# Kernel optimization log

Measured on AMD Instinct MI355X. Metric: run time of the kernel, lower is better.

Reference implementation:

```python
"""One inference step of a 4-layer hybrid causal decoder trunk (no embedding, no head).

Layer pattern: even layers = [A: dilated sliding-window attention (LongNet mixture, QK-norm, NoPE) || B: Griffin RG-LRU]
sharing one combined input projection and one output projection; odd layers = [C: HGRN2 || D: GLA], same scheme.
Every layer: x += Mix(RMSNorm(x)); x += ConvFFN(RMSNorm(x)), ConvFFN = gated MLP with causal width-3 depthwise conv
on the gate branch before SiLU.

Inputs: x_prompt (BATCH, SEQ, D_MODEL); x_sample (DEC_BATCH, DEC_SEQ, D_MODEL);
  cache_attn_kv  (N_EVEN, DEC_BATCH, min(WINDOW_MAX, PAST_LEN), 2, H_A, DH_A)  last window rows of QK-normed K and V
  state_lru_conv (N_EVEN, DEC_BATCH, CONV_B-1, W_B)   last 3 pre-conv RG-LRU inputs
  state_lru_h    (N_EVEN, DEC_BATCH, W_B)             RG-LRU hidden state
  state_hgrn     (N_ODD, DEC_BATCH, H_C, DK_C, DV_C)  HGRN2 matrix state
  state_gla      (N_ODD, DEC_BATCH, H_D, DK_D, DV_D)  GLA matrix state
  state_ffn_conv (DEPTH, DEC_BATCH, CONV_F-1, D_FF)   last 2 up-projected gate rows of the ConvFFN
  followed by the weights.
Output tuple:
  y_prompt (BATCH, SEQ, D_MODEL), y_sample (DEC_BATCH, DEC_SEQ, D_MODEL),
  kv_prompt (N_EVEN, BATCH, min(WINDOW_MAX, SEQ), 2, H_A, DH_A), kv_sample (N_EVEN, DEC_BATCH, DEC_SEQ, 2, H_A, DH_A) [new rows],
  lru_conv_prompt (N_EVEN, BATCH, 3, W_B), lru_conv_sample (N_EVEN, DEC_BATCH, 3, W_B),
  lru_h_prompt (N_EVEN, BATCH, W_B), lru_h_sample (N_EVEN, DEC_BATCH, W_B),
  hgrn_prompt (N_ODD, BATCH, H_C, DK_C, DV_C), hgrn_sample (N_ODD, DEC_BATCH, H_C, DK_C, DV_C),
  gla_prompt (N_ODD, BATCH, H_D, DK_D, DV_D), gla_sample (N_ODD, DEC_BATCH, H_D, DK_D, DV_D),
  ffn_conv_prompt (DEPTH, BATCH, 2, D_FF), ffn_conv_sample (DEPTH, DEC_BATCH, 2, D_FF).
"""
import jax, jax.numpy as jnp
from jax import lax
import numpy as np

D_MODEL = 2048
BATCH = 2
SEQ = 4096
DEPTH = 4
DEC_BATCH = 8
DEC_SEQ = 8
PAST_LEN = 16384

N_EVEN = (DEPTH + 1) // 2
N_ODD = DEPTH // 2
EPS = 1e-6
NEG_BIG = -1e30

H_A = 8
DH_A = 128
W_A = H_A * DH_A
DILATED_GROUPS = ((128, 1), (512, 4), (2048, 16))
WINDOW_MAX = 2048
ATTN_BLOCK = 128

W_B = 1024
H_B = 8
BH_B = W_B // H_B
CONV_B = 4
LRU_C = 8.0

H_C = 8
DK_C = 128
DV_C = 128
KEY_C = H_C * DK_C
W_C = H_C * DV_C

H_D = 4
DK_D = 128
DV_D = 256
KEY_D = H_D * DK_D
W_D = H_D * DV_D
GATE_RANK = 16
GLA_TAU = 16.0
CHUNK = 64

D_FF = 5504
CONV_F = 3

IN_AB = 3 * W_A + 2 * W_B
MIX_AB = W_A + W_B
IN_CD = 2 * KEY_C + 2 * W_C + 2 * KEY_D + 2 * W_D + GATE_RANK
MIX_CD = W_C + W_D


F32 = jnp.float32


def rmsnorm(x, g):
    xf = x.astype(F32)
    y = xf * lax.rsqrt(jnp.mean(xf * xf, axis=-1, keepdims=True) + EPS)
    return (y * g.astype(F32)).astype(x.dtype)


def split_cols(z, sizes):
    idx = np.cumsum(sizes)[:-1].tolist()
    return jnp.split(z, idx, axis=-1)


def causal_dwconv(x, buf, w, b):
    width = w.shape[0]
    T = x.shape[1]
    xp = jnp.concatenate([buf.astype(x.dtype), x], axis=1)
    y = b
    for j in range(width):
        y = y + w[j] * xp[:, j:j + T]
    return y, xp[:, xp.shape[1] - (width - 1):]


def dilated_attn_prompt(q, k, v, window, dilation):
    Bb, S, H, Dh = q.shape
    n = window // dilation
    QB = ATTN_BLOCK
    span = dilation * QB
    Sp = -(-S // span) * span
    NB = Sp // span

    def split(t):
        t = jnp.pad(t, ((0, 0), (0, Sp - S), (0, 0), (0, 0)))
        t = t.reshape(Bb, NB, QB, dilation, H, Dh)
        return jnp.transpose(t, (0, 3, 1, 2, 4, 5))

    def with_prev(t):
        prev = jnp.pad(t, ((0, 0), (0, 0), (1, 0), (0, 0), (0, 0), (0, 0)))[:, :, :-1]
        return jnp.concatenate([prev, t], axis=3)

    qb = split(q)
    kb = with_prev(split(k))
    vb = with_prev(split(v))
    s = jnp.einsum('brnihd,brnjhd->brnhij', qb, kb).astype(F32) * (Dh ** -0.5)
    nb = jnp.arange(NB)[:, None, None]
    ii = jnp.arange(QB)[None, :, None]
    jj = jnp.arange(2 * QB)[None, None, :]
    rel = ii - jj + QB
    valid = (rel >= 0) & (rel <= n) & (nb * QB + jj - QB >= 0)
    s = jnp.where(valid[None, None, :, None], s, NEG_BIG)
    m = jnp.max(s, axis=-1, keepdims=True)
    pr = jnp.where(valid[None, None, :, None], jnp.exp(s - m), 0.0)
    den = jnp.sum(pr, axis=-1)
    o = jnp.einsum('brnhij,brnjhd->brnihd', pr, vb.astype(F32)) / jnp.swapaxes(den, 3, 4)[..., None]
    lse = jnp.swapaxes(m[..., 0] + jnp.log(den), 3, 4)
    o = jnp.transpose(o, (0, 2, 3, 1, 4, 5)).reshape(Bb, Sp, H, Dh)[:, :S]
    lse = jnp.transpose(lse, (0, 2, 3, 1, 4)).reshape(Bb, Sp, H)[:, :S]
    return o, lse


def dilated_attn_step(q, kc, vc, window, dilation, L):
    T = q.shape[1]
    Dh = q.shape[-1]
    n = window // dilation
    idx = L + jnp.arange(T)[:, None] - dilation * jnp.arange(n + 1)[None, :]
    valid = idx >= 0
    idx = jnp.maximum(idx, 0)
    kg = jnp.take(kc, idx, axis=1)
    vg = jnp.take(vc, idx, axis=1)
    s = jnp.einsum('bthd,btjhd->bthj', q, kg).astype(F32) * (Dh ** -0.5)
    s = jnp.where(valid[None, :, None, :], s, NEG_BIG)
    m = jnp.max(s, axis=-1, keepdims=True)
    pr = jnp.where(valid[None, :, None, :], jnp.exp(s - m), 0.0)
    den = jnp.sum(pr, axis=-1)
    o = jnp.einsum('bthj,btjhd->bthd', pr, vg.astype(F32)) / den[..., None]
    return o, m[..., 0] + jnp.log(den)


def combine_dilations(res):
    outs = jnp.stack([o for o, _ in res])
    w = jax.nn.softmax(jnp.stack([l for _, l in res]), axis=0)
    return jnp.sum(w[..., None] * outs, axis=0)


def _lin_combine(left, right):
    a_l, u_l = left
    a_r, u_r = right
    return a_l * a_r, a_r * u_l + u_r


def rg_lru(x, h0, wa, ba, wx, bx, lam):
    Bb, T, _ = x.shape
    xf = x.astype(F32)
    xh = xf.reshape(Bb, T, H_B, BH_B)
    r = jax.nn.sigmoid(jnp.einsum('bthi,hij->bthj', xh, wa.astype(F32)).reshape(Bb, T, W_B) + ba)
    ig = jax.nn.sigmoid(jnp.einsum('bthi,hij->bthj', xh, wx.astype(F32)).reshape(Bb, T, W_B) + bx)
    log_a = -LRU_C * r * jax.nn.softplus(-lam.astype(F32))
    a = jnp.exp(log_a)
    u = jnp.sqrt(-jnp.expm1(2.0 * log_a)) * (ig * xf)
    u = u.at[:, 0].add(a[:, 0] * h0.astype(F32))
    _, h = lax.associative_scan(_lin_combine, (a, u), axis=1)
    return h, h[:, -1]


def chunk_gla(q, k, v, lg, s0):
    Bb, T, H, K = q.shape
    V = v.shape[-1]
    c = min(CHUNK, T)
    Tp = -(-T // c) * c

    def to_chunks(t):
        t = jnp.pad(t.astype(F32), ((0, 0), (0, Tp - T), (0, 0), (0, 0)))
        return jnp.moveaxis(t.reshape(Bb, Tp // c, c, H, t.shape[-1]), 1, 0)

    tri = jnp.tril(jnp.ones((c, c), bool))[None, :, :, None, None]

    def step(S, inp):
        qc, kc, vc, gc = inp
        b = jnp.cumsum(gc, axis=1)
        o_inter = jnp.einsum('bthk,bhkv->bthv', qc * jnp.exp(b), S)
        diff = b[:, :, None] - b[:, None, :]
        decay = jnp.where(tri, jnp.exp(jnp.where(tri, diff, 0.0)), 0.0)
        A = jnp.einsum('bthk,bshk,btshk->bhts', qc, kc, decay)
        o_intra = jnp.einsum('bhts,bshv->bthv', A, vc)
        b_last = b[:, -1]
        kdec = kc * jnp.exp(b_last[:, None] - b)
        S_new = jnp.exp(b_last)[..., None] * S + jnp.einsum('bshk,bshv->bhkv', kdec, vc)
        return S_new, o_inter + o_intra

    s_T, o = lax.scan(step, s0.astype(F32), (to_chunks(q), to_chunks(k), to_chunks(v), to_chunks(lg)))
    o = jnp.moveaxis(o, 0, 1).reshape(Bb, Tp, H, V)[:, :T]
    return o, s_T


def mix_ab(hn, p, i, kv_buf, conv_buf, h0):
    Bb, T, _ = hn.shape
    q, k, v, xb, gb = split_cols(hn @ p['w_in_ab'][i], (W_A, W_A, W_A, W_B, W_B))
    q = rmsnorm(q.reshape(Bb, T, H_A, DH_A), p['q_norm'][i])
    k = rmsnorm(k.reshape(Bb, T, H_A, DH_A), p['k_norm'][i])
    v = v.reshape(Bb, T, H_A, DH_A)
    if kv_buf is None:
        res = [dilated_attn_prompt(q, k, v, w, d) for (w, d) in DILATED_GROUPS]
        new_kv = jnp.stack([k, v], axis=2)[:, T - min(WINDOW_MAX, T):]
    else:
        L = kv_buf.shape[1]
        kc = jnp.concatenate([kv_buf[:, :, 0].astype(k.dtype), k], axis=1)
        vc = jnp.concatenate([kv_buf[:, :, 1].astype(v.dtype), v], axis=1)
        res = [dilated_attn_step(q, kc, vc, w, d, L) for (w, d) in DILATED_GROUPS]
        new_kv = jnp.stack([k, v], axis=2)
    o_a = combine_dilations(res).reshape(Bb, T, W_A)
    xc, new_conv = causal_dwconv(xb, conv_buf, p['lru_conv_w'][i], p['lru_conv_b'][i])
    hs, h_last = rg_lru(xc, h0, p['lru_wa'][i], p['lru_ba'][i], p['lru_wx'][i], p['lru_bx'][i], p['lru_lambda'][i])
    o_b = hs * jax.nn.gelu(gb.astype(F32))
    y = jnp.concatenate([o_a, o_b], axis=-1).astype(hn.dtype) @ p['w_out_ab'][i]
    return y, new_kv, new_conv, h_last


def mix_cd(hn, p, i, lb, s_c0, s_d0):
    Bb, T, _ = hn.shape
    qc, fc, ic, gc, qd, kd, vd, rd, ad = split_cols(
        hn @ p['w_in_cd'][i], (KEY_C, KEY_C, W_C, W_C, KEY_D, KEY_D, W_D, W_D, GATE_RANK))
    zf = fc.astype(F32).reshape(Bb, T, H_C, DK_C)
    lbh = lb.reshape(H_C, DK_C)
    log_f = jnp.log(lbh + (1.0 - lbh) * jax.nn.sigmoid(zf))
    k_c = (1.0 - lbh) * jax.nn.sigmoid(-zf)
    o_c, s_c = chunk_gla(qc.reshape(Bb, T, H_C, DK_C), k_c, ic.reshape(Bb, T, H_C, DV_C), log_f, s_c0)
    o_c = rmsnorm(o_c, p['hgrn_norm'][i]) * jax.nn.silu(gc.astype(F32).reshape(Bb, T, H_C, DV_C))
    z_a = ad.astype(F32) @ p['gla_wg2'][i].astype(F32) + p['gla_bg'][i]
    log_alpha = (jax.nn.log_sigmoid(z_a) / GLA_TAU).reshape(Bb, T, H_D, DK_D)
    o_d, s_d = chunk_gla(qd.reshape(Bb, T, H_D, DK_D) * (DK_D ** -0.5), kd.reshape(Bb, T, H_D, DK_D),
                         vd.reshape(Bb, T, H_D, DV_D), log_alpha, s_d0)
    o_d = rmsnorm(o_d, p['gla_norm'][i]) * jax.nn.silu(rd.astype(F32).reshape(Bb, T, H_D, DV_D))
    y = jnp.concatenate([o_c.reshape(Bb, T, W_C), o_d.reshape(Bb, T, W_D)], axis=-1).astype(hn.dtype) @ p['w_out_cd'][i]
    return y, s_c, s_d


def conv_ffn(hn, p, layer, buf):
    g, u = split_cols(hn @ p['ffn_w_up'][layer], (D_FF, D_FF))
    gc, new_buf = causal_dwconv(g, buf, p['ffn_conv_w'][layer], p['ffn_conv_b'][layer])
    return (jax.nn.silu(gc) * u) @ p['ffn_w_down'][layer], new_buf


def run_trunk(x, p, st):
    Bb = x.shape[0]
    dt = x.dtype
    pr = jax.nn.softmax(p['hgrn_lb_logits'].astype(F32), axis=0)
    lower_bounds = jnp.cumsum(pr, axis=0) - pr[0]
    kvs, convs, hs, shg, sgl, ffs = [], [], [], [], [], []
    for layer in range(DEPTH):
        i = layer // 2
        hn = rmsnorm(x, p['norm_mix'][layer])
        if layer % 2 == 0:
            if st is None:
                kv_buf = None
                conv_buf = jnp.zeros((Bb, CONV_B - 1, W_B), dt)
                h0 = jnp.zeros((Bb, W_B), F32)
            else:
                kv_buf, conv_buf, h0 = st[0][i], st[1][i], st[2][i]
            y, n_kv, n_conv, n_h = mix_ab(hn, p, i, kv_buf, conv_buf, h0)
            kvs.append(n_kv)
            convs.append(n_conv)
            hs.append(n_h)
        else:
            if st is None:
                s_c0 = jnp.zeros((Bb, H_C, DK_C, DV_C), F32)
                s_d0 = jnp.zeros((Bb, H_D, DK_D, DV_D), F32)
            else:
                s_c0, s_d0 = st[3][i], st[4][i]
            y, n_c, n_d = mix_cd(hn, p, i, lower_bounds[i], s_c0, s_d0)
            shg.append(n_c)
            sgl.append(n_d)
        x = x + y.astype(dt)
        hn = rmsnorm(x, p['norm_ffn'][layer])
        fbuf = jnp.zeros((Bb, CONV_F - 1, D_FF), dt) if st is None else st[5][layer]
        y, n_f = conv_ffn(hn, p, layer, fbuf)
        ffs.append(n_f)
        x = x + y.astype(dt)
    return x, jnp.stack(kvs), jnp.stack(convs), jnp.stack(hs), jnp.stack(shg), jnp.stack(sgl), jnp.stack(ffs)


def setup_inputs(seed: int = 0) -> dict:
    key = jax.random.key(seed)
    ks = iter(jax.random.split(key, 48))

    def nrm(shape, scale):
        return scale * jax.random.normal(next(ks), shape, F32)

    l_a = min(WINDOW_MAX, PAST_LEN)
    a_init = jax.random.uniform(next(ks), (N_EVEN, W_B), F32, 0.9, 0.999)
    s = a_init ** (1.0 / LRU_C)
    lru_lambda = jnp.log(s) - jnp.log1p(-s)
    return {
        'x_prompt': nrm((BATCH, SEQ, D_MODEL), 1.0),
        'x_sample': nrm((DEC_BATCH, DEC_SEQ, D_MODEL), 1.0),
        'cache_attn_kv': nrm((N_EVEN, DEC_BATCH, l_a, 2, H_A, DH_A), 1.0),
        'state_lru_conv': nrm((N_EVEN, DEC_BATCH, CONV_B - 1, W_B), 1.0),
        'state_lru_h': nrm((N_EVEN, DEC_BATCH, W_B), 0.5),
        'state_hgrn': nrm((N_ODD, DEC_BATCH, H_C, DK_C, DV_C), 1.0),
        'state_gla': nrm((N_ODD, DEC_BATCH, H_D, DK_D, DV_D), 1.0),
        'state_ffn_conv': nrm((DEPTH, DEC_BATCH, CONV_F - 1, D_FF), 1.0),
        'norm_mix': 1.0 + nrm((DEPTH, D_MODEL), 0.02),
        'norm_ffn': 1.0 + nrm((DEPTH, D_MODEL), 0.02),
        'w_in_ab': nrm((N_EVEN, D_MODEL, IN_AB), D_MODEL ** -0.5),
        'q_norm': 1.0 + nrm((N_EVEN, DH_A), 0.02),
        'k_norm': 1.0 + nrm((N_EVEN, DH_A), 0.02),
        'lru_conv_w': nrm((N_EVEN, CONV_B, W_B), CONV_B ** -0.5),
        'lru_conv_b': nrm((N_EVEN, W_B), 0.01),
        'lru_wa': nrm((N_EVEN, H_B, BH_B, BH_B), BH_B ** -0.5),
        'lru_ba': nrm((N_EVEN, W_B), 0.01),
        'lru_wx': nrm((N_EVEN, H_B, BH_B, BH_B), BH_B ** -0.5),
        'lru_bx': nrm((N_EVEN, W_B), 0.01),
        'lru_lambda': lru_lambda,
        'w_out_ab': nrm((N_EVEN, MIX_AB, D_MODEL), MIX_AB ** -0.5),
        'w_in_cd': nrm((N_ODD, D_MODEL, IN_CD), D_MODEL ** -0.5),
        'hgrn_lb_logits': nrm((N_ODD, KEY_C), 1.0),
        'hgrn_norm': 1.0 + nrm((N_ODD, DV_C), 0.02),
        'gla_wg2': nrm((N_ODD, GATE_RANK, KEY_D), GATE_RANK ** -0.5),
        'gla_bg': nrm((N_ODD, KEY_D), 0.01),
        'gla_norm': 1.0 + nrm((N_ODD, DV_D), 0.02),
        'w_out_cd': nrm((N_ODD, MIX_CD, D_MODEL), MIX_CD ** -0.5),
        'ffn_w_up': nrm((DEPTH, D_MODEL, 2 * D_FF), D_MODEL ** -0.5),
        'ffn_conv_w': nrm((DEPTH, CONV_F, D_FF), CONV_F ** -0.5),
        'ffn_conv_b': nrm((DEPTH, D_FF), 0.01),
        'ffn_w_down': nrm((DEPTH, D_FF, D_MODEL), D_FF ** -0.5),
    }


def reference(x_prompt, x_sample, cache_attn_kv, state_lru_conv, state_lru_h, state_hgrn, state_gla,
              state_ffn_conv, norm_mix, norm_ffn, w_in_ab, q_norm, k_norm, lru_conv_w, lru_conv_b, lru_wa,
              lru_ba, lru_wx, lru_bx, lru_lambda, w_out_ab, w_in_cd, hgrn_lb_logits, hgrn_norm, gla_wg2, gla_bg,
              gla_norm, w_out_cd, ffn_w_up, ffn_conv_w, ffn_conv_b, ffn_w_down):
    p = {
        'norm_mix': norm_mix, 'norm_ffn': norm_ffn, 'w_in_ab': w_in_ab, 'q_norm': q_norm, 'k_norm': k_norm,
        'lru_conv_w': lru_conv_w, 'lru_conv_b': lru_conv_b, 'lru_wa': lru_wa, 'lru_ba': lru_ba,
        'lru_wx': lru_wx, 'lru_bx': lru_bx, 'lru_lambda': lru_lambda, 'w_out_ab': w_out_ab,
        'w_in_cd': w_in_cd, 'hgrn_lb_logits': hgrn_lb_logits, 'hgrn_norm': hgrn_norm, 'gla_wg2': gla_wg2,
        'gla_bg': gla_bg, 'gla_norm': gla_norm, 'w_out_cd': w_out_cd, 'ffn_w_up': ffn_w_up,
        'ffn_conv_w': ffn_conv_w, 'ffn_conv_b': ffn_conv_b, 'ffn_w_down': ffn_w_down,
    }
    y_prompt, p_kv, p_conv, p_h, p_hgrn, p_gla, p_ffn = run_trunk(x_prompt, p, None)
    st = (cache_attn_kv, state_lru_conv, state_lru_h, state_hgrn, state_gla, state_ffn_conv)
    y_sample, s_kv, s_conv, s_h, s_hgrn, s_gla, s_ffn = run_trunk(x_sample, p, st)
    return (y_prompt, y_sample, p_kv, s_kv, p_conv, s_conv, p_h, s_h, p_hgrn, s_hgrn, p_gla, s_gla, p_ffn, s_ffn)
```

## Files before the change

### kernel.hip

```cpp
#include <hip/hip_runtime.h>
namespace mk {
#define MK_LAS __attribute__((address_space(3)))
#define MK_GAS __attribute__((address_space(1)))
typedef unsigned short bf16_t;
typedef short bf16x8 __attribute__((ext_vector_type(8)));
typedef short s16x4 __attribute__((ext_vector_type(4)));
typedef float f32x4 __attribute__((ext_vector_type(4)));
typedef float f32x2 __attribute__((ext_vector_type(2)));
typedef unsigned u32x4 __attribute__((ext_vector_type(4)));
typedef unsigned u32x2 __attribute__((ext_vector_type(2)));

constexpr int D = 2048, NB = 2, SEQ = 4096, MP = NB * SEQ, SB = 8, ST = 8, MS = SB * ST, MT = MP + MS;
constexpr int HA = 8, DH = 128, WA = 1024, WB = 1024, HB_ = 8, LA = 2048;
constexpr int N_AB = 5120, N_CD = 7680, N_CD_SRC = 7184, N_CDZ = 7168, FF = 5504, N_UP = 2 * FF;
constexpr int HC = 8, HD_ = 4, DK = 128, DVC = 128, DVD = 256;
constexpr float EPS = 1e-6f;
constexpr int NCHUNK = SEQ / 64;
constexpr int ZC_QC = 0, ZC_KC = 1024, ZC_IC = 2048, ZC_GC = 3072, ZC_QD = 4096, ZC_KD = 4608, ZC_VD = 5120, ZC_RD = 6144;

constexpr size_t MiB = 1u << 20;
constexpr size_t WS_CTL = 0, CTL_BYTES = 1 * MiB;
constexpr size_t WS_WINAB = 1 * MiB, SZ_WINAB = (size_t)N_AB * D * 2;
constexpr size_t WS_WOUTAB = WS_WINAB + 2 * SZ_WINAB, SZ_WOUT = (size_t)D * D * 2;
constexpr size_t WS_WINCD = WS_WOUTAB + 2 * SZ_WOUT, SZ_WINCD = (size_t)N_CD * D * 2;
constexpr size_t WS_WOUTCD = WS_WINCD + 2 * SZ_WINCD;
constexpr size_t WS_WUP = WS_WOUTCD + 2 * SZ_WOUT, SZ_WUP = (size_t)N_UP * D * 2;
constexpr size_t WS_WDN = WS_WUP + 4 * SZ_WUP, SZ_WDN = (size_t)D * FF * 2;
constexpr size_t WS_WLRU = WS_WDN + 4 * SZ_WDN, SZ_WLRU = (size_t)2 * 8 * 2 * 128 * 128 * 2;
constexpr size_t WS_LB = WS_WLRU + SZ_WLRU;
constexpr size_t WS_XB16 = WS_LB + 64 * 1024;
constexpr size_t WS_Z = WS_XB16 + 33 * MiB;
constexpr size_t WS_LG = WS_Z + 112 * MiB;
constexpr size_t WS_SC = WS_LG + 48 * MiB;
constexpr size_t WS_MIX = WS_SC + 64 * MiB;
constexpr size_t WS_ZS = WS_MIX + 33 * MiB;
constexpr size_t WS_GUS = WS_ZS + 2 * MiB;
constexpr size_t WS_GHEAD = WS_GUS + 3 * MiB;
constexpr size_t WS_GTAIL = WS_GHEAD + 3 * MiB;
constexpr size_t WS_RSS = WS_GTAIL + 2 * MiB;
constexpr size_t RSS_P_FLOATS = (size_t)9 * MP * 8, RSS_S_FLOATS = (size_t)9 * MS * 128;
constexpr size_t WS_END = WS_RSS + 3 * MiB;
static_assert((RSS_P_FLOATS + RSS_S_FLOATS) * 4 <= 3 * MiB && (size_t)MT * FF * 2 <= 112 * MiB && (size_t)MP * N_CDZ * 2 <= 112 * MiB && (size_t)MT * D * 2 <= 33 * MiB, "ws map");
constexpr int CW_TMO = 0, CW_CODE = 1, CW_BAR = 4096, CW_Q = 8192;
constexpr int RING_BYTES = 131072, EPI_OFF = RING_BYTES, EPI_BYTES = 12288, MISC_OFF = EPI_OFF + EPI_BYTES, LDS_BYTES = 147456;
static_assert(MISC_OFF + 256 <= LDS_BYTES, "lds");

__device__ __forceinline__ unsigned f2bf(float f) { unsigned u = __builtin_bit_cast(unsigned, f); return (u + 0x7fffu + ((u >> 16) & 1u)) >> 16; }
__device__ __forceinline__ unsigned pk2(float lo, float hi) { return f2bf(lo) | (f2bf(hi) << 16); }
__device__ __forceinline__ float bf2f(unsigned short b) { return __builtin_bit_cast(float, ((unsigned)b) << 16); }
__device__ __forceinline__ float bflo(unsigned w) { return __builtin_bit_cast(float, w << 16); }
__device__ __forceinline__ float bfhi(unsigned w) { return __builtin_bit_cast(float, w & 0xffff0000u); }
__device__ __forceinline__ unsigned cvt_pk_bf16(float lo, float hi) { unsigned r; asm volatile("v_cvt_pk_bf16_f32 %0, %1, %2" : "=v"(r) : "v"(lo), "v"(hi)); return r; }
__device__ __forceinline__ float fast_exp2(float x) { return __builtin_amdgcn_exp2f(x); }
__device__ __forceinline__ float fast_exp(float x) { return __builtin_amdgcn_exp2f(x * 1.44269504089f); }
__device__ __forceinline__ float fast_rcp(float x) { return __builtin_amdgcn_rcpf(x); }
__device__ __forceinline__ float sigmoid_f(float x) { return fast_rcp(1.0f + fast_exp(-x)); }
__device__ __forceinline__ float silu_f(float x) { return x * sigmoid_f(x); }
__device__ __forceinline__ float gelu_tanh_f(float x) { const float u = 0.7978845608028654f * (x + 0.044715f * x * x * x); return x * sigmoid_f(2.0f * u); }
template <class T> __device__ __forceinline__ MK_GAS T* launder(T* p) { MK_GAS T* q = (MK_GAS T*)p; asm volatile("" : "+v"(q)); return q; }
template <class T> __device__ __forceinline__ MK_GAS T* launder(MK_GAS T* q) { asm volatile("" : "+v"(q)); return q; }
__device__ __forceinline__ int opaque_bid() { int b = (int)blockIdx.x; asm volatile("" : "+s"(b)); return b; }
__device__ __forceinline__ int lane_id() { int l; asm volatile("v_mbcnt_lo_u32_b32 %0, -1, 0\n\tv_mbcnt_hi_u32_b32 %0, -1, %0" : "=v"(l)); return l; }
__device__ __forceinline__ int opaque_tid(int wave) { int l; asm volatile("v_mbcnt_lo_u32_b32 %0, -1, 0\n\tv_mbcnt_hi_u32_b32 %0, -1, %0" : "=v"(l)); return wave * 64 + l; }
__device__ __forceinline__ float fast_rsq(float x) { return __builtin_amdgcn_rsqf(x); }
__device__ __forceinline__ float fast_sqrt(float x) { return __builtin_amdgcn_sqrtf(x); }
__device__ __forceinline__ float fast_ln(float x) { return 0.69314718056f * __builtin_amdgcn_logf(x); }
__device__ __forceinline__ float softplus_acc(float x) { if (x > 20.f) return x; const float e = fast_exp(x); const float ser = e * (1.0f + e * (-0.5f + e * (0.33333333f + e * (-0.25f + e * 0.2f)))); return e < 0.06f ? ser : fast_ln(1.0f + e); }
__device__ __forceinline__ float one_minus_exp(float x) { const float ser = -x * (1.0f + x * (0.5f + x * (0.16666667f + x * (0.041666668f + x * 0.0083333338f)))); return x > -0.3f ? ser : 1.0f - fast_exp(x); }
__device__ __forceinline__ float rss_p(const float* part, int row) { const f32x4 a = *(const f32x4*)(part + (size_t)row * 8), b = *(const f32x4*)(part + (size_t)row * 8 + 4); return ((a[0] + a[1]) + (a[2] + a[3])) + ((b[0] + b[1]) + (b[2] + b[3])); }
__device__ __forceinline__ float rss_s(const float* part, int row) { float s = 0.f; const f32x4* p = (const f32x4*)(part + (size_t)row * 128);
#pragma unroll 8
    for (int j = 0; j < 32; ++j) { const f32x4 a = p[j]; s += (a[0] + a[1]) + (a[2] + a[3]); } return s; }
__device__ __forceinline__ float bperm(int srclane, float v) { return __builtin_bit_cast(float, __builtin_amdgcn_ds_bpermute(srclane << 2, __builtin_bit_cast(int, v))); }
#define SHX(v, mask) bperm(lane ^ (mask), (v))
#define SHUP(v, d) bperm(lane >= (d) ? lane - (d) : lane, (v))
#define SHL(v, src) bperm((src), (v))
#define LDS_WAIT() asm volatile("s_waitcnt lgkmcnt(0)" ::: "memory")
#define VM_WAIT() asm volatile("s_waitcnt vmcnt(0)" ::: "memory")

#define XB_TMO      128
#define XB_XCNT(j)  (256  + 64 * (j))
#define XB_XSUB(j)  (1280 + 64 * (j))
#define XB_XGEN(j)  (2304 + 64 * (j))
#define XB_TOP      3328
#define XB_TOPGEN   3392
#define XCD_BAR_WORDS 3456
#define XB_SPIN_CAP (1u << 22)
__device__ __forceinline__ unsigned xb_ld(unsigned* p)              { return __hip_atomic_load(p, __ATOMIC_RELAXED, __HIP_MEMORY_SCOPE_AGENT); }
__device__ __forceinline__ unsigned xb_add(unsigned* p, unsigned v) { return __hip_atomic_fetch_add(p, v, __ATOMIC_RELAXED, __HIP_MEMORY_SCOPE_AGENT); }
__device__ __forceinline__ unsigned xb_xcc_id() { return (unsigned)__builtin_amdgcn_s_getreg((3 << 11) | 20) & 0xFu; }
#define XB_SPIN(cond, bar) do { unsigned _sp = 0; while (cond) { __builtin_amdgcn_s_sleep(1); \
    if ((++_sp & 255u) == 0u) { if (xb_ld(&(bar)[XB_TMO])) break; if (_sp > XB_SPIN_CAP) { atomicAdd(&(bar)[XB_TMO], 1u); break; } } } } while (0)
struct XcdBarrier { unsigned* bar; unsigned x; volatile MK_LAS unsigned* st; };
__device__ __forceinline__ XcdBarrier xcd_barrier_post(unsigned* bar, volatile MK_LAS unsigned* st, int wave) {
    XcdBarrier b; b.bar = bar; b.x = xb_xcc_id(); b.st = st;
    if (wave == 0 && lane_id() == 0) (void)xb_add(&bar[XB_XCNT(b.x)], 1u);
    return b;
}
__device__ __forceinline__ void xcd_barrier_complete(unsigned* bar, unsigned x, unsigned& nloc, unsigned& nx) {
    const unsigned G = gridDim.x * gridDim.y * gridDim.z;
    unsigned sum, cnt, mine, sp = 0u;
    for (;;) {
        sum = 0u; cnt = 0u; mine = 0u;
#pragma unroll
        for (unsigned j = 0; j < 16; ++j) { const unsigned c = xb_ld(&bar[XB_XCNT(j)]); sum += c; cnt += (c > 0u) ? 1u : 0u; mine = (j == x) ? c : mine; }
        if (sum == G) break;
        __builtin_amdgcn_s_sleep(1);
        if ((++sp & 255u) == 0u) { if (xb_ld(&bar[XB_TMO])) break; if (sp > XB_SPIN_CAP) { atomicAdd(&bar[XB_TMO], 1u); break; } }
    }
    nloc = mine > 0u ? mine : 1u; nx = cnt > 0u ? cnt : 1u;
}
__device__ __forceinline__ void xcd_barrier(const XcdBarrier& b, int wave) {
    asm volatile("s_waitcnt vmcnt(0)" ::: "memory");
    __syncthreads();
    if (wave == 0 && lane_id() == 0) {
        unsigned* bar = b.bar; unsigned bx = xb_xcc_id(); asm volatile("" : "+s"(bx));
        __builtin_amdgcn_s_waitcnt(0);
        unsigned nloc = b.st[0], nx = b.st[1];
        if (nloc == 0u) { xcd_barrier_complete(bar, bx, nloc, nx); b.st[0] = nloc; b.st[1] = nx; }
        const unsigned old = xb_add(&bar[XB_XSUB(bx)], 1u);
        const unsigned gen = old / nloc;
        if (old + 1u == (gen + 1u) * nloc) {
            __builtin_amdgcn_fence(__ATOMIC_RELEASE, "agent");
            asm volatile("s_waitcnt vmcnt(0)" ::: "memory");
            const unsigned og = xb_add(&bar[XB_TOP], 1u);
            const unsigned tg = og / nx;
            if (og + 1u == (tg + 1u) * nx) xb_add(&bar[XB_TOPGEN], 1u);
            else XB_SPIN(xb_ld(&bar[XB_TOPGEN]) == tg, bar);
            __builtin_amdgcn_fence(__ATOMIC_ACQUIRE, "agent");
            xb_add(&bar[XB_XGEN(bx)], 1u);
            asm volatile("s_waitcnt vmcnt(0)" ::: "memory");
        } else {
            XB_SPIN(xb_ld(&bar[XB_XGEN(bx)]) == gen, bar);
            __builtin_amdgcn_fence(__ATOMIC_ACQUIRE, "agent");
            asm volatile("s_waitcnt vmcnt(0)" ::: "memory");
        }
    }
    __syncthreads();
}

constexpr int BM = 256, BK = 64, HALF = 128, HTB = HALF * BK * 2, STAGE_BYTES = 8 * HTB, NXCD = 8, WGM = 8;
__host__ __device__ __forceinline__ int lds_byte(int r, int c) { const int st = (r >> 4) * 2 + (c >> 5), rr = r & 15, cc = c & 31, ob = rr * 64 + cc * 2; return st * 1024 + (ob ^ (((ob >> 9) & 1) << 5)); }
__host__ __device__ __forceinline__ void stage_rc(int b, int& R, int& C) { const int st = b / 1024, sb = b % 1024, swz = sb ^ (((sb >> 9) & 1) << 5); R = (st >> 1) * 16 + swz / 64; C = (st & 1) * 32 + (swz % 64) / 2; }
__host__ __device__ __forceinline__ int perm32(int rho) { const int n = rho >> 4, i = rho & 15; return 8 * (i >> 2) + 4 * n + (i & 3); }
struct Unit { int pm, pn; };
struct Gemm { const bf16_t* A; const bf16_t* Bt; int M, N, K; };
struct StaticOrder {
    int nM, nN, nwg, G, c;
    __device__ __forceinline__ void init(int M, int N, int G_, int c_) { nM = M / BM; nN = N / BM; nwg = nM * nN; G = G_; c = c_; }
    __device__ __forceinline__ bool next(int i, Unit& u) const {
        const long L = (long)i * G + c; if (L >= nwg) return false;
        int wgid = (int)L; { const int q = nwg / NXCD, r = nwg % NXCD, xcd = wgid % NXCD, off = wgid / NXCD; wgid = (xcd < r ? xcd * (q + 1) : r * (q + 1) + (xcd - r) * q) + off; }
        const int nig = WGM * nN, gid = wgid / nig, fm = gid * WGM, gsz = (nM - fm) < WGM ? (nM - fm) : WGM;
        u.pm = fm + ((wgid % nig) % gsz); u.pn = (wgid % nig) / gsz; return true;
    }
};
template <class Epi>
__device__ __forceinline__ void gemm_phase(MK_LAS unsigned char* lds, const Gemm g, const StaticOrder& S, const Epi& E, int wave_id) {
    const int tid = opaque_tid(wave_id), wid = wave_id, lane = tid & 63, wr = wid >> 2, wc = wid & 3, fr = lane & 15, fq = lane >> 4;
    const int K = g.K, nt = K / BK;
    unsigned voffA[2], voffB[2];
#pragma unroll
    for (int i = 0; i < 2; ++i) { int R, C; stage_rc(tid * 16 + i * 8192, R, C); const int Rb = Epi::PERM ? ((R & ~31) + perm32(R & 31)) : R;
        voffA[i] = (unsigned)(R * K + C) * 2u; voffB[i] = (unsigned)(Rb * K + C) * 2u; }
    const size_t kstep = (size_t)(BK * 2);
    const size_t hstep = (size_t)HALF * K * 2;
    const size_t tstep = 2 * hstep;
    const unsigned ldsw = (unsigned)wid * 1024u;
    const int aoff = lds_byte(wr * 64 + fr, fq * 8), boff = lds_byte(wc * 32 + fr, fq * 8);
#define PG8_SA(b, h) (((b) * 2 + (h)) * HTB)
#define PG8_SB(b, h) ((4 + (b) * 2 + (h)) * HTB)
#define PG8_STAGE(bufoff, gbase, voff) do { _Pragma("unroll") for (int _i = 0; _i < 2; ++_i) \
        __builtin_amdgcn_global_load_lds((const unsigned*)((const char*)(gbase) + (voff)[_i]), (MK_LAS unsigned*)(lds + (bufoff) + ldsw + _i * 8192), 16, 0, 0); } while (0)
#define PG8_LDA(dst, b, h) do { _Pragma("unroll") for (int m = 0; m < 4; ++m) _Pragma("unroll") for (int k = 0; k < 2; ++k) dst[m][k] = *(const MK_LAS bf16x8*)(lds + PG8_SA(b, h) + aoff + m * 2048 + k * 1024); } while (0)
#define PG8_LDB(dst, b, h) do { _Pragma("unroll") for (int n = 0; n < 2; ++n) _Pragma("unroll") for (int k = 0; k < 2; ++k) dst[n][k] = *(const MK_LAS bf16x8*)(lds + PG8_SB(b, h) + boff + n * 2048 + k * 1024); } while (0)
#define PG8_MMA(ai, bj, At, Bt) do { __builtin_amdgcn_s_setprio(1); _Pragma("unroll") for (int m = 0; m < 4; ++m) _Pragma("unroll") for (int n = 0; n < 2; ++n) _Pragma("unroll") for (int k = 0; k < 2; ++k) \
        acc[ai][bj][m][n] = __builtin_amdgcn_mfma_f32_16x16x32_bf16(Bt[n][k], At[m][k], acc[ai][bj][m][n], 0, 0, 0); __builtin_amdgcn_s_setprio(0); } while (0)
#define PG8_WAIT_V(n) asm volatile("s_waitcnt vmcnt(" #n ")" ::: "memory")
#define PG8_WAIT_L(n) asm volatile("s_waitcnt lgkmcnt(" #n ")" ::: "memory")
#define PG8_BAR __builtin_amdgcn_s_barrier()
#define PG8_SCHED __builtin_amdgcn_sched_barrier(0)
    Unit cur, nxt; int ui = 0;
    if (!S.next(0, cur)) return;
    f32x4 acc[2][2][4][2];
#pragma unroll
    for (int a = 0; a < 2; ++a)
#pragma unroll
        for (int b = 0; b < 2; ++b)
#pragma unroll
            for (int m = 0; m < 4; ++m)
#pragma unroll
                for (int n = 0; n < 2; ++n) acc[a][b][m][n] = (f32x4){0.f, 0.f, 0.f, 0.f};
    bf16x8 At[4][2], B0[2][2], B1[2][2];
    const char* cA = (const char*)g.A + (size_t)cur.pm * tstep; const char* cB = (const char*)g.Bt + (size_t)cur.pn * tstep;
    PG8_STAGE(PG8_SB(0, 0), cB, voffB); PG8_STAGE(PG8_SB(0, 1), cB + hstep, voffB); PG8_STAGE(PG8_SA(0, 0), cA, voffA); PG8_STAGE(PG8_SA(0, 1), cA + hstep, voffA);
    if (wr == 1) PG8_BAR;
    PG8_WAIT_V(2); PG8_BAR;
    PG8_STAGE(PG8_SB(1, 0), cB + kstep, voffB); PG8_STAGE(PG8_SA(1, 0), cA + kstep, voffA); PG8_STAGE(PG8_SB(1, 1), cB + hstep + kstep, voffB);
    PG8_WAIT_V(6); PG8_BAR;
    for (;;) {
        const bool has_next = S.next(ui + 1, nxt);
        const char* nA = has_next ? (const char*)g.A + (size_t)nxt.pm * tstep : cA; const char* nB = has_next ? (const char*)g.Bt + (size_t)nxt.pn * tstep : cB;
        for (int t = 0; t < nt; t += 2) {
            const bool last = (t == nt - 2);
            const char* a1 = cA + (size_t)(t + 1) * kstep;
            const char* a2 = last ? nA : cA + (size_t)(t + 2) * kstep; const char* b2 = last ? nB : cB + (size_t)(t + 2) * kstep;
            const char* a3 = a2 + kstep; const char* b3 = b2 + kstep;
            PG8_LDB(B0, 0, 0); PG8_LDB(B1, 0, 1); PG8_SCHED; PG8_LDA(At, 0, 0); PG8_STAGE(PG8_SA(1, 1), a1 + hstep, voffA);
            PG8_WAIT_V(8); PG8_WAIT_L(0); PG8_BAR; PG8_MMA(0, 0, At, B0); PG8_MMA(0, 1, At, B1); PG8_BAR; PG8_SCHED;
            PG8_LDA(At, 0, 1); PG8_STAGE(PG8_SB(0, 0), b2, voffB); PG8_STAGE(PG8_SB(0, 1), b2 + hstep, voffB); PG8_STAGE(PG8_SA(0, 0), a2, voffA);
            PG8_WAIT_V(8); PG8_WAIT_L(0); PG8_BAR; PG8_MMA(1, 0, At, B0); PG8_MMA(1, 1, At, B1); PG8_BAR; PG8_SCHED;
            PG8_LDB(B0, 1, 0); PG8_LDB(B1, 1, 1); PG8_SCHED; PG8_LDA(At, 1, 0); PG8_STAGE(PG8_SA(0, 1), a2 + hstep, voffA);
            PG8_WAIT_V(8); PG8_WAIT_L(0); PG8_BAR; PG8_MMA(0, 0, At, B0); PG8_MMA(0, 1, At, B1); PG8_BAR; PG8_SCHED;
            PG8_LDA(At, 1, 1); PG8_STAGE(PG8_SB(1, 0), b3, voffB); PG8_STAGE(PG8_SB(1, 1), b3 + hstep, voffB); PG8_STAGE(PG8_SA(1, 0), a3, voffA);
            PG8_WAIT_V(8); PG8_WAIT_L(0); PG8_BAR; PG8_MMA(1, 0, At, B0); PG8_MMA(1, 1, At, B1); PG8_BAR; PG8_SCHED;
        }
        if (wr == 0) PG8_BAR;
        E(acc, cur, wr, wc, fr, fq, lds + EPI_OFF);
        if (!has_next) break;
#pragma unroll
        for (int a = 0; a < 2; ++a)
#pragma unroll
            for (int b = 0; b < 2; ++b)
#pragma unroll
                for (int m = 0; m < 4; ++m)
#pragma unroll
                    for (int n = 0; n < 2; ++n) acc[a][b][m][n] = (f32x4){0.f, 0.f, 0.f, 0.f};
        cur = nxt; cA = nA; cB = nB; ++ui;
        if (wr == 1) PG8_BAR;
    }
    PG8_WAIT_V(0);
    PG8_BAR;
#undef PG8_SA
#undef PG8_SB
#undef PG8_STAGE
#undef PG8_LDA
#undef PG8_LDB
#undef PG8_MMA
#undef PG8_WAIT_V
#undef PG8_WAIT_L
#undef PG8_SCHED
}
}
namespace mk {
typedef f32x4 Acc[2][2][4][2];

struct EpiRes {
    static constexpr bool PERM = false;
    const float* base; float* xout; bf16_t* xb16; float* rssp;
    __device__ __forceinline__ void operator()(Acc& acc, const Unit& u, int wr, int wc, int fr, int fq, MK_LAS unsigned char* lds) const {
        asm volatile("" : "+v"(fr), "+v"(fq)); const int lane = fq * 16 + fr;
        const int row0 = u.pm * BM + wr * 64 + fr, col0 = u.pn * BM + wc * 32 + 4 * fq;
        MK_LAS float* P = (MK_LAS float*)lds;
#pragma unroll
        for (int ai = 0; ai < 2; ++ai)
#pragma unroll
            for (int m = 0; m < 4; ++m) { const int row = row0 + ai * HALF + m * 16; const unsigned off = (unsigned)row * D + col0; float ss = 0.f;
#pragma unroll
                for (int bj = 0; bj < 2; ++bj)
#pragma unroll
                    for (int n = 0; n < 2; ++n) { const unsigned o = off + bj * HALF + n * 16; const f32x4 v = acc[ai][bj][m][n] + *(const f32x4*)(base + o);
                        *(f32x4*)(xout + o) = v; u32x2 w; w.x = cvt_pk_bf16(v[0], v[1]); w.y = cvt_pk_bf16(v[2], v[3]); *(u32x2*)(xb16 + o) = w;
                        ss += (v[0] * v[0] + v[1] * v[1]) + (v[2] * v[2] + v[3] * v[3]); }
                ss += SHX(ss, 16); ss += SHX(ss, 32);
                if (fq == 0) P[(ai * HALF + wr * 64 + m * 16 + fr) * 4 + wc] = ss;
                asm volatile("" ::: "memory"); }
        LDS_WAIT(); __builtin_amdgcn_s_barrier(); asm volatile("" ::: "memory");
        if (fq == 0) {
#pragma unroll
            for (int ai = 0; ai < 2; ++ai)
#pragma unroll
                for (int m = 0; m < 4; ++m) if (((ai * 4 + m) >> 1) == wc) { const int rl = ai * HALF + wr * 64 + m * 16 + fr; const f32x4 p = *(const MK_LAS f32x4*)(P + rl * 4);
                    rssp[(unsigned)(u.pm * BM + rl) * 8 + u.pn] = (p[0] + p[1]) + (p[2] + p[3]); } }
    }
};

struct EpiInAB {
    static constexpr bool PERM = true;
    bf16_t* Z; const float* rss; const float* qn; const float* kn; float* kv_out; float* conv_out;
    __device__ __forceinline__ void operator()(Acc& acc, const Unit& u, int wr, int wc, int fr, int fq, MK_LAS unsigned char* lds) const {
        asm volatile("" : "+v"(fr), "+v"(fq)); const int lane = fq * 16 + fr;
        const int kind = u.pn >> 2; const int row0 = u.pm * BM + wr * 64 + fr; const int cw = (u.pn & 3) * 256 + wc * 32 + 8 * fq;
        MK_LAS float* P = (MK_LAS float*)lds;
#pragma unroll
        for (int ai = 0; ai < 2; ++ai)
#pragma unroll
            for (int m = 0; m < 4; ++m) { const float rs = fast_rsq(rss_p(rss, row0 + ai * HALF + m * 16) * (1.0f / D) + EPS);
#pragma unroll
                for (int bj = 0; bj < 2; ++bj) { acc[ai][bj][m][0] = acc[ai][bj][m][0] * rs; acc[ai][bj][m][1] = acc[ai][bj][m][1] * rs;
                    if (kind <= 1) { const f32x4 v = acc[ai][bj][m][0], x = acc[ai][bj][m][1]; float s = ((v[0] * v[0] + v[1] * v[1]) + (v[2] * v[2] + v[3] * v[3])) + ((x[0] * x[0] + x[1] * x[1]) + (x[2] * x[2] + x[3] * x[3]));
                        s += SHX(s, 16); s += SHX(s, 32);
                        if (fq == 0) P[((ai * HALF + wr * 64 + m * 16 + fr) * 2 + bj) * 4 + wc] = s; } }
                asm volatile("" ::: "memory"); }
        f32x4 g0 = (f32x4){1.f, 1.f, 1.f, 1.f}, g1 = g0;
        if (kind <= 1) { LDS_WAIT(); __builtin_amdgcn_s_barrier(); asm volatile("" ::: "memory");
            const float* gp = (kind == 0 ? qn : kn) + wc * 32 + 8 * fq; g0 = *(const f32x4*)gp; g1 = *(const f32x4*)(gp + 4); }
#pragma unroll
        for (int ai = 0; ai < 2; ++ai)
#pragma unroll
            for (int m = 0; m < 4; ++m) { const int row = row0 + ai * HALF + m * 16; const int t = row & (SEQ - 1), b = row >> 12;
#pragma unroll
                for (int bj = 0; bj < 2; ++bj) { f32x4 v0 = acc[ai][bj][m][0], v1 = acc[ai][bj][m][1];
                    if (kind <= 1) { const f32x4 p = *(const MK_LAS f32x4*)(P + ((ai * HALF + wr * 64 + m * 16 + fr) * 2 + bj) * 4);
                        const float hs = fast_rsq(((p[0] + p[1]) + (p[2] + p[3])) * (1.0f / DH) + EPS); v0 = v0 * hs * g0; v1 = v1 * hs * g1; }
                    u32x4 w; w.x = cvt_pk_bf16(v0[0], v0[1]); w.y = cvt_pk_bf16(v0[2], v0[3]); w.z = cvt_pk_bf16(v1[0], v1[1]); w.w = cvt_pk_bf16(v1[2], v1[3]);
                    *(u32x4*)(Z + (unsigned)row * N_AB + kind * 1024 + cw + bj * HALF) = w;
                    if ((kind == 1 || kind == 2) && t >= SEQ - LA) { float* o = kv_out + (((unsigned)b * LA + (t - (SEQ - LA))) * 2 + (kind - 1)) * WA + cw + bj * HALF; *(f32x4*)o = v0; *(f32x4*)(o + 4) = v1; }
                    if (kind == 3 && t >= SEQ - 3) { float* o = conv_out + ((unsigned)b * 3 + (t - (SEQ - 3))) * WB + cw + bj * HALF; *(f32x4*)o = v0; *(f32x4*)(o + 4) = v1; } }
                asm volatile("" ::: "memory"); }
    }
};

struct EpiInCD {
    static constexpr bool PERM = true;
    bf16_t* Z; const float* rss; const float* lb; const float* bg; float* lgc; float* lgd;
    __device__ __forceinline__ void operator()(Acc& acc, const Unit& u, int wr, int wc, int fr, int fq, MK_LAS unsigned char*) const {
        asm volatile("" : "+v"(fr), "+v"(fq));
        const int pn = u.pn; const int row0 = u.pm * BM + wr * 64 + fr; const int c8 = wc * 32 + 8 * fq;
        const int mode = (pn >= 4 && pn < 8) ? 1 : (pn >= 28 ? 2 : 0);
        const float sc = (pn == 16 || pn == 17) ? 0.08838834764831845f : 1.0f;
#pragma unroll
        for (int ai = 0; ai < 2; ++ai)
#pragma unroll
            for (int m = 0; m < 4; ++m) { const int row = row0 + ai * HALF + m * 16; const float rs = sc * fast_rsq(rss_p(rss, row) * (1.0f / D) + EPS);
#pragma unroll
                for (int bj = 0; bj < 2; ++bj) { f32x4 v0 = acc[ai][bj][m][0] * rs, v1 = acc[ai][bj][m][1] * rs; const int ct = c8 + bj * HALF;
                    if (mode == 1) { const int ck = (pn - 4) * 256 + ct; const f32x4 l0 = *(const f32x4*)(lb + ck), l1 = *(const f32x4*)(lb + ck + 4); f32x4 g0, g1;
#pragma unroll
                        for (int j = 0; j < 4; ++j) { const float s0 = sigmoid_f(v0[j]), s1 = sigmoid_f(v1[j]);
                            g0[j] = fmaxf(fast_ln(l0[j] + (1.0f - l0[j]) * s0), -60.0f); g1[j] = fmaxf(fast_ln(l1[j] + (1.0f - l1[j]) * s1), -60.0f);
                            v0[j] = (1.0f - l0[j]) * (1.0f - s0); v1[j] = (1.0f - l1[j]) * (1.0f - s1); }
                        float* o = lgc + (unsigned)row * 1024 + ck; *(f32x4*)o = g0; *(f32x4*)(o + 4) = g1; }
                    if (mode == 2) { const int ck = (pn - 28) * 256 + ct; const f32x4 b0 = *(const f32x4*)(bg + ck), b1 = *(const f32x4*)(bg + ck + 4); f32x4 g0, g1;
#pragma unroll
                        for (int j = 0; j < 4; ++j) { const float x0 = v0[j] + b0[j], x1 = v1[j] + b1[j];
                            g0[j] = (fminf(x0, 0.f) - fast_ln(1.0f + fast_exp(-fabsf(x0)))) * 0.0625f;
                            g1[j] = (fminf(x1, 0.f) - fast_ln(1.0f + fast_exp(-fabsf(x1)))) * 0.0625f; }
                        float* o = lgd + (unsigned)row * 512 + ck; *(f32x4*)o = g0; *(f32x4*)(o + 4) = g1; }
                    else { u32x4 w; w.x = cvt_pk_bf16(v0[0], v0[1]); w.y = cvt_pk_bf16(v0[2], v0[3]); w.z = cvt_pk_bf16(v1[0], v1[1]); w.w = cvt_pk_bf16(v1[2], v1[3]);
                        *(u32x4*)(Z + (unsigned)row * N_CDZ + pn * 256 + ct) = w; } } }
    }
};

struct EpiUp {
    static constexpr bool PERM = true;
    bf16_t* HB; const float* rss; const float* cw; const float* cb; float* ghead; float* gtail; float* ffn_out;
    __device__ __forceinline__ void operator()(Acc& acc, const Unit& u, int wr, int wc, int fr, int fq, MK_LAS unsigned char* lds) const {
        asm volatile("" : "+v"(fr), "+v"(fq));
        const int lane = fq * 16 + fr; const int row0 = u.pm * BM + wr * 64 + fr; const int c8 = wc * 32 + 8 * fq, cg = u.pn * 128 + c8;
        MK_LAS float* T = (MK_LAS float*)lds;
#pragma unroll
        for (int ai = 0; ai < 2; ++ai)
#pragma unroll
            for (int m = 0; m < 4; ++m) { const float rs = fast_rsq(rss_p(rss, row0 + ai * HALF + m * 16) * (1.0f / D) + EPS);
#pragma unroll
                for (int bj = 0; bj < 2; ++bj) { acc[ai][bj][m][0] = acc[ai][bj][m][0] * rs; acc[ai][bj][m][1] = acc[ai][bj][m][1] * rs; } }
        if (fr >= 14) {
#pragma unroll
            for (int ai = 0; ai < 2; ++ai) { MK_LAS float* t = T + ((2 * ai + wr) * 2 + (fr - 14)) * 128 + c8; *(MK_LAS f32x4*)t = acc[ai][0][3][0]; *(MK_LAS f32x4*)(t + 4) = acc[ai][0][3][1]; }
        }
        LDS_WAIT(); __builtin_amdgcn_s_barrier(); asm volatile("" ::: "memory");
        const int s1 = (lane & 48) | ((fr + 15) & 15), s2 = (lane & 48) | ((fr + 14) & 15);
        const bool first_tile = (u.pm & 15) == 0;
#pragma unroll
        for (int n = 0; n < 2; ++n) {
            const f32x4 w0 = *(const f32x4*)(cw + cg + 4 * n), w1 = *(const f32x4*)(cw + FF + cg + 4 * n), w2 = *(const f32x4*)(cw + 2 * FF + cg + 4 * n), bb = *(const f32x4*)(cb + cg + 4 * n);
#pragma unroll
            for (int ai = 0; ai < 2; ++ai) { const int grp = 2 * ai + wr; f32x4 prev1, prev2;
                if (grp == 0) { prev1 = (f32x4){0.f, 0.f, 0.f, 0.f}; prev2 = prev1; }
                else { const f32x4 r63 = *(const MK_LAS f32x4*)(T + ((grp - 1) * 2 + 1) * 128 + c8 + 4 * n), r62 = *(const MK_LAS f32x4*)(T + ((grp - 1) * 2 + 0) * 128 + c8 + 4 * n); prev1 = r63; prev2 = (fr == 0) ? r62 : r63; }
#pragma unroll
                for (int m = 0; m < 4; ++m) { const int row = row0 + ai * HALF + m * 16; const f32x4 x = acc[ai][0][m][n]; f32x4 r1, r2, hv;
#pragma unroll
                    for (int j = 0; j < 4; ++j) { r1[j] = SHL(x[j], s1); r2[j] = SHL(x[j], s2); }
                    const f32x4 p1 = (fr >= 1) ? r1 : prev1, p2 = (fr >= 2) ? r2 : prev2;
                    prev1 = r1; prev2 = r2;
                    const f32x4 gc = bb + w0 * p2 + w1 * p1 + w2 * x; const f32x4 uu = acc[ai][1][m][n];
#pragma unroll
                    for (int j = 0; j < 4; ++j) hv[j] = silu_f(gc[j]) * uu[j];
                    const bool deferred = (grp == 0) && (m == 0) && (fr < 2) && !first_tile;
                    if (!deferred) { u32x2 w; w.x = cvt_pk_bf16(hv[0], hv[1]); w.y = cvt_pk_bf16(hv[2], hv[3]); *(u32x2*)(HB + (unsigned)row * FF + cg + 4 * n) = w; }
                    else { float* o = ghead + ((unsigned)u.pm * 2 + fr) * (2 * FF) + cg + 4 * n; *(f32x4*)o = x; *(f32x4*)(o + FF) = uu; }
                    if (grp == 3 && m == 3 && fr >= 14) { *(f32x4*)(gtail + ((unsigned)u.pm * 2 + (fr - 14)) * FF + cg + 4 * n) = x;
                        if ((u.pm & 15) == 15) *(f32x4*)(ffn_out + ((unsigned)(u.pm >> 4) * 2 + (fr - 14)) * FF + cg + 4 * n) = x; }
                    asm volatile("" ::: "memory"); } } }
    }
};

template <int NT> struct SgLd { static constexpr int LDR = 16 * NT + 4, SLAB = 64 * LDR; };
template <int NT> __device__ __forceinline__ float sred4(const MK_LAS float* red, int row, int col) { constexpr int LDR = SgLd<NT>::LDR, SLAB = SgLd<NT>::SLAB; const MK_LAS float* p = red + row * LDR + col; return (p[0] + p[SLAB]) + (p[2 * SLAB] + p[3 * SLAB]); }
template <int NT> __device__ __forceinline__ void sgemm_tile(MK_LAS float* red, const bf16_t* A, const bf16_t* Bt, int K, int n0, int wave, int lane) {
    constexpr int LDR = SgLd<NT>::LDR, SLAB = SgLd<NT>::SLAB;
    f32x4 acc[4][NT];
#pragma unroll
    for (int a = 0; a < 4; ++a)
#pragma unroll
        for (int b = 0; b < NT; ++b) acc[a][b] = (f32x4){0.f, 0.f, 0.f, 0.f};
    const int fr = lane & 15, g = lane >> 4;
    const bf16_t* ap = A + (size_t)fr * K + 8 * g; const bf16_t* bp = Bt + (size_t)(n0 + fr) * K + 8 * g;
    for (int ks = wave; ks < K / 32; ks += 8) { bf16x8 a[4], b[NT];
#pragma unroll
        for (int mt = 0; mt < 4; ++mt) a[mt] = *(const bf16x8*)(ap + (size_t)(16 * mt) * K + 32 * ks);
#pragma unroll
        for (int nt = 0; nt < NT; ++nt) b[nt] = *(const bf16x8*)(bp + (size_t)(16 * nt) * K + 32 * ks);
#pragma unroll
        for (int mt = 0; mt < 4; ++mt)
#pragma unroll
            for (int nt = 0; nt < NT; ++nt) acc[mt][nt] = __builtin_amdgcn_mfma_f32_16x16x32_bf16(a[mt], b[nt], acc[mt][nt], 0, 0, 0); }
    MK_LAS float* slab = red + (wave & 3) * SLAB;
    if (wave < 4) {
#pragma unroll
        for (int mt = 0; mt < 4; ++mt)
#pragma unroll
            for (int nt = 0; nt < NT; ++nt)
#pragma unroll
                for (int e = 0; e < 4; ++e) slab[(16 * mt + 4 * g + e) * LDR + 16 * nt + fr] = acc[mt][nt][e]; }
    LDS_WAIT(); __syncthreads();
    if (wave >= 4) {
#pragma unroll
        for (int mt = 0; mt < 4; ++mt)
#pragma unroll
            for (int nt = 0; nt < NT; ++nt)
#pragma unroll
                for (int e = 0; e < 4; ++e) slab[(16 * mt + 4 * g + e) * LDR + 16 * nt + fr] += acc[mt][nt][e]; }
    LDS_WAIT(); __syncthreads();
}
}
namespace mk {
struct Args { const float* in[32]; float* out; unsigned char* ws; int nlayers; int pad; };
struct Frame {
    MK_LAS unsigned char* lds; unsigned* ctl; unsigned char* ws; float* out; const float* const* in;
    int tid, lane, wave, vcu, G;
};
constexpr size_t O_YP = 0, O_YS = O_YP + (size_t)MP * D, O_KVP = O_YS + (size_t)MS * D, O_KVS = O_KVP + (size_t)2 * NB * LA * 2 * WA, O_CONVP = O_KVS + (size_t)2 * SB * ST * 2 * WA,
    O_CONVS = O_CONVP + (size_t)2 * NB * 3 * WB, O_HP = O_CONVS + (size_t)2 * SB * 3 * WB, O_HS = O_HP + (size_t)2 * NB * WB, O_HGP = O_HS + (size_t)2 * SB * WB,
    O_HGS = O_HGP + (size_t)2 * NB * HC * DK * DVC, O_GLP = O_HGS + (size_t)2 * SB * HC * DK * DVC, O_GLS = O_GLP + (size_t)2 * NB * HD_ * DK * DVD, O_FFP = O_GLS + (size_t)2 * SB * HD_ * DK * DVD,
    O_FFS = O_FFP + (size_t)4 * NB * 2 * FF, O_END = O_FFS + (size_t)4 * SB * 2 * FF;
enum { I_XP = 0, I_XS, I_KV, I_SCONV, I_SH, I_SHG, I_SGL, I_SFF, I_NMIX, I_NFFN, I_WINAB, I_QN, I_KN, I_LCW, I_LCB, I_LWA, I_LBA, I_LWX, I_LBX, I_LLAM, I_WOUTAB, I_WINCD, I_LBL, I_HGN, I_WG2, I_BG, I_GLN, I_WOUTCD, I_WUP, I_FCW, I_FCB, I_WDN };

__device__ __forceinline__ float* rss_ptr(Frame& F, int idx) { return (float*)(F.ws + WS_RSS) + (size_t)idx * MP * 8; }
__device__ __forceinline__ float* rss_sptr(Frame& F, int idx) { return (float*)(F.ws + WS_RSS) + RSS_P_FLOATS + (size_t)idx * MS * 128; }
__device__ __forceinline__ float wave_sum(float v, int lane) {
#pragma unroll
    for (int o = 1; o < 64; o <<= 1) v += SHX(v, o);
    return v;
}
__device__ __forceinline__ int q_next(Frame& F, int q) {
    volatile MK_LAS int* slot = (volatile MK_LAS int*)(F.lds + MISC_OFF + 64);
    __syncthreads();
    if (F.tid == 0) *slot = (int)__hip_atomic_fetch_add(F.ctl + CW_Q + 64 * q, 1u, __ATOMIC_RELAXED, __HIP_MEMORY_SCOPE_AGENT);
    __syncthreads();
    return *slot;
}

__device__ __forceinline__ void p0_item(const float* W, int K, int ldw, int n_src0, bf16_t* WT, int n_dst0, int k0, const float* gain, MK_LAS float* scr, int lane) {
#pragma unroll 8
    for (int i = 0; i < 32; ++i) { const int kk = 2 * i + (lane >> 5); const float gv = gain ? gain[k0 + kk] : 1.0f; scr[kk * 33 + (lane & 31)] = W[(size_t)(k0 + kk) * ldw + n_src0 + (lane & 31)] * gv; }
    LDS_WAIT(); asm volatile("" ::: "memory");
    const int c = lane & 7;
#pragma unroll
    for (int j = 0; j < 4; ++j) { const int n = (lane >> 3) + 8 * j; const MK_LAS float* s = scr + (8 * c) * 33 + n;
        u32x4 o; o.x = pk2(s[0 * 33], s[1 * 33]); o.y = pk2(s[2 * 33], s[3 * 33]); o.z = pk2(s[4 * 33], s[5 * 33]); o.w = pk2(s[6 * 33], s[7 * 33]);
        *(u32x4*)(WT + (size_t)(n_dst0 + n) * K + k0 + 8 * c) = o; }
    LDS_WAIT(); asm volatile("" ::: "memory");
}
__device__ __forceinline__ void p0_prologue(Frame& F) {
    MK_LAS float* scr = (MK_LAS float*)(F.lds + F.wave * 16384);
    const int gw = F.vcu * 8 + F.wave, NGW = F.G * 8; const int lane = F.lane;
    constexpr int I_AB = 32 * 160, I_O = 32 * 64, I_CD = 32 * 224, I_UP = 32 * 344, I_DN = 86 * 64;
    constexpr int PER_PAIR = I_AB + I_O + I_CD + I_O, PER_LAYER = I_UP + I_DN, NITEMS = 2 * PER_PAIR + 4 * PER_LAYER;
    for (int it = gw; it < NITEMS; it += NGW) {
        int r = it;
        if (r < 2 * PER_PAIR) { const int i = r / PER_PAIR; r -= i * PER_PAIR;
            if (r < I_AB) { const int kb = r / 160, nb = r % 160; p0_item(F.in[I_WINAB] + (size_t)i * D * N_AB, D, N_AB, 32 * nb, (bf16_t*)(F.ws + WS_WINAB + i * SZ_WINAB), 32 * nb, 64 * kb, F.in[I_NMIX] + (2 * i) * D, scr, lane); continue; } r -= I_AB;
            if (r < I_O) { const int kb = r / 64, nb = r % 64; p0_item(F.in[I_WOUTAB] + (size_t)i * D * D, D, D, 32 * nb, (bf16_t*)(F.ws + WS_WOUTAB + i * SZ_WOUT), 32 * nb, 64 * kb, nullptr, scr, lane); continue; } r -= I_O;
            if (r < I_CD) { const int kb = r / 224, nb = r % 224; p0_item(F.in[I_WINCD] + (size_t)i * D * N_CD_SRC, D, N_CD_SRC, 32 * nb, (bf16_t*)(F.ws + WS_WINCD + i * SZ_WINCD), 32 * nb, 64 * kb, F.in[I_NMIX] + (2 * i + 1) * D, scr, lane); continue; } r -= I_CD;
            { const int kb = r / 64, nb = r % 64; p0_item(F.in[I_WOUTCD] + (size_t)i * D * D, D, D, 32 * nb, (bf16_t*)(F.ws + WS_WOUTCD + i * SZ_WOUT), 32 * nb, 64 * kb, nullptr, scr, lane); continue; }
        }
        r -= 2 * PER_PAIR; const int l = r / PER_LAYER; r -= l * PER_LAYER;
        if (r < I_UP) { const int kb = r / 344, nb = r % 344; const int tile = nb >> 3, j32 = nb & 7;
            const int nsrc = (j32 < 4) ? tile * 128 + 32 * j32 : FF + tile * 128 + 32 * (j32 - 4);
            p0_item(F.in[I_WUP] + (size_t)l * D * N_UP, D, N_UP, nsrc, (bf16_t*)(F.ws + WS_WUP + l * SZ_WUP), 32 * nb, 64 * kb, F.in[I_NFFN] + l * D, scr, lane); continue; } r -= I_UP;
        { const int kb = r / 64, nb = r % 64; p0_item(F.in[I_WDN] + (size_t)l * FF * D, FF, D, 32 * nb, (bf16_t*)(F.ws + WS_WDN + l * SZ_WDN), 32 * nb, 64 * kb, nullptr, scr, lane); }
    }
    const int gt = F.vcu * 512 + F.tid, NGT = F.G * 512;
    for (int it = gt; it < 2 * 512 * (D / 8); it += NGT) { const int k8 = it % (D / 8), n = (it / (D / 8)) % 512, i = it / (512 * (D / 8));
        const float* W = F.in[I_WINCD] + (size_t)i * D * N_CD_SRC; const float* g2 = F.in[I_WG2] + (size_t)i * 16 * 512; const float* gn = F.in[I_NMIX] + (2 * i + 1) * D; float v[8];
#pragma unroll
        for (int j = 0; j < 8; ++j) { const int k = 8 * k8 + j; float s = 0.f;
#pragma unroll
            for (int r = 0; r < 16; ++r) s += W[(size_t)k * N_CD_SRC + N_CDZ + r] * g2[r * 512 + n];
            v[j] = s * gn[k]; }
        u32x4 o; o.x = pk2(v[0], v[1]); o.y = pk2(v[2], v[3]); o.z = pk2(v[4], v[5]); o.w = pk2(v[6], v[7]);
        *(u32x4*)((bf16_t*)(F.ws + WS_WINCD + i * SZ_WINCD) + (size_t)(N_CDZ + n) * D + 8 * k8) = o; }
    for (int it = gt; it < 2 * 8 * 2 * 128 * 16; it += NGT) { const int i8 = it % 16, o_ = (it / 16) % 128, gate = (it / 2048) % 2, h = (it / 4096) % 8, i = it / 32768;
        const float* W = F.in[gate ? I_LWX : I_LWA] + ((size_t)(i * 8 + h) * 128) * 128; float v[8];
#pragma unroll
        for (int j = 0; j < 8; ++j) v[j] = W[(size_t)(8 * i8 + j) * 128 + o_];
        u32x4 o; o.x = pk2(v[0], v[1]); o.y = pk2(v[2], v[3]); o.z = pk2(v[4], v[5]); o.w = pk2(v[6], v[7]);
        *(u32x4*)((bf16_t*)(F.ws + WS_WLRU) + ((size_t)((i * 8 + h) * 2 + gate) * 128 + o_) * 128 + 8 * i8) = o; }
    for (int k = gt; k < 1024; k += NGT) { const float a = F.in[I_LBL][k], b = F.in[I_LBL][1024 + k]; const float m = fmaxf(a, b), ea = expf(a - m), eb = expf(b - m), p0 = ea / (ea + eb), p1 = eb / (ea + eb);
        float* lb = (float*)(F.ws + WS_LB); lb[k] = p0 - p0; lb[1024 + k] = (p0 + p1) - p0; }
    for (int m = gw; m < MT; m += NGW) { const float* xr = (m < MP) ? F.in[I_XP] + (size_t)m * D : F.in[I_XS] + (size_t)(m - MP) * D; bf16_t* orow = (bf16_t*)(F.ws + WS_XB16) + (size_t)m * D; float s = 0.f;
#pragma unroll
        for (int j = 0; j < 8; ++j) { const f32x4 v = *(const f32x4*)(xr + 4 * lane + 256 * j); s += (v[0] * v[0] + v[1] * v[1]) + (v[2] * v[2] + v[3] * v[3]);
            u32x2 w; w.x = pk2(v[0], v[1]); w.y = pk2(v[2], v[3]); *(u32x2*)(orow + 4 * lane + 256 * j) = w; }
        s = wave_sum(s, lane);
        if (m < MP) { if (lane < 8) rss_ptr(F, 0)[(size_t)m * 8 + lane] = lane == 0 ? s : 0.f; } else { rss_sptr(F, 0)[(size_t)(m - MP) * 128 + lane] = lane == 0 ? s : 0.f; rss_sptr(F, 0)[(size_t)(m - MP) * 128 + 64 + lane] = 0.f; } }
}

__device__ __forceinline__ void sample_units_range(Frame& F, int nwg_main, int nsu, int& s0, int& sstep) {
    const int rem = nwg_main % F.G; const int c = opaque_bid();
    if (rem == 0) { s0 = c; sstep = F.G; } else if (c >= rem) { s0 = c - rem; sstep = F.G - rem; } else { s0 = nsu; sstep = 1; }
}
__device__ __forceinline__ void sample_in_ab(Frame& F, int i, const bf16_t* Wt, const float* rss) {
    MK_LAS float* red = (MK_LAS float*)F.lds; int s0, sstep; sample_units_range(F, 32 * (N_AB / 256), N_AB / 128, s0, sstep);
    const bf16_t* A = (const bf16_t*)(F.ws + WS_XB16) + (size_t)MP * D; float* zs = (float*)(F.ws + WS_ZS);
    for (int su = s0; su < N_AB / 128; su += sstep) {
        sgemm_tile<8>(red, A, Wt, D, 128 * su, F.wave, F.lane);
        const int lane = F.lane; const int row = F.tid >> 3, part = F.tid & 7, kind = su >> 3, cw = (su & 7) * 128 + 16 * part; const float rs = fast_rsq(rss_s(rss, row) * (1.0f / D) + EPS);
        float v[16]; float ss = 0.f;
#pragma unroll
        for (int j = 0; j < 16; ++j) { v[j] = sred4<8>(red, row, 16 * part + j) * rs; ss += v[j] * v[j]; }
        if (kind <= 1) { ss += SHX(ss, 1); ss += SHX(ss, 2); ss += SHX(ss, 4); const float hs = fast_rsq(ss * (1.0f / DH) + EPS); const float* gp = F.in[kind ? I_KN : I_QN] + i * DH + 16 * part;
#pragma unroll
            for (int j = 0; j < 16; ++j) v[j] = v[j] * hs * gp[j]; }
        float* zo = zs + (size_t)row * N_CD + 128 * su + 16 * part;
#pragma unroll
        for (int j = 0; j < 16; ++j) zo[j] = v[j];
        if (kind == 1 || kind == 2) { float* o = F.out + O_KVS + (((size_t)i * MS + row) * 2 + (kind - 1)) * WA + cw;
#pragma unroll
            for (int j = 0; j < 16; ++j) o[j] = v[j]; }
        if (kind == 3 && (row & 7) >= 5) { float* o = F.out + O_CONVS + (((size_t)i * SB + (row >> 3)) * 3 + ((row & 7) - 5)) * WB + cw;
#pragma unroll
            for (int j = 0; j < 16; ++j) o[j] = v[j]; }
        __syncthreads();
    }
}
__device__ __forceinline__ void sample_plain(Frame& F, const bf16_t* Wt, const float* rss, int N, int nwg_main, float* dst, int ldd, bool up_map) {
    MK_LAS float* red = (MK_LAS float*)F.lds; int s0, sstep; sample_units_range(F, nwg_main, N / 128, s0, sstep);
    const bf16_t* A = (const bf16_t*)(F.ws + WS_XB16) + (size_t)MP * D;
    for (int su = s0; su < N / 128; su += sstep) {
        sgemm_tile<8>(red, A, Wt, D, 128 * su, F.wave, F.lane);
        const int row = F.tid >> 3, part = F.tid & 7; const float rs = fast_rsq(rss_s(rss, row) * (1.0f / D) + EPS);
        const int col = up_map ? ((su & 1) * FF + (su >> 1) * 128) : 128 * su;
        float* o = dst + (size_t)row * ldd + col + 16 * part;
#pragma unroll
        for (int j = 0; j < 16; ++j) o[j] = sred4<8>(red, row, 16 * part + j) * rs;
        __syncthreads();
    }
}
__device__ __forceinline__ void sample_res(Frame& F, const bf16_t* A, const bf16_t* Wt, int K, const float* base, float* rss_next) {
    MK_LAS float* red = (MK_LAS float*)F.lds; int s0, sstep; sample_units_range(F, 256, D / 16, s0, sstep);
    float* xout = F.out + O_YS; bf16_t* xb = (bf16_t*)(F.ws + WS_XB16) + (size_t)MP * D;
    for (int su = s0; su < D / 16; su += sstep) {
        sgemm_tile<1>(red, A, Wt, K, 16 * su, F.wave, F.lane);
        const int lane = F.lane; const int row = F.tid >> 3, c2 = 2 * (F.tid & 7); const size_t o = (size_t)row * D + 16 * su + c2;
        const float v0 = base[o] + sred4<1>(red, row, c2), v1 = base[o + 1] + sred4<1>(red, row, c2 + 1);
        xout[o] = v0; xout[o + 1] = v1; *(unsigned*)(xb + o) = pk2(v0, v1);
        float ss = v0 * v0 + v1 * v1; ss += SHX(ss, 1); ss += SHX(ss, 2); ss += SHX(ss, 4);
        if ((F.tid & 7) == 0) rss_next[(size_t)row * 128 + su] = ss;
        __syncthreads();
    }
}

__device__ __forceinline__ void ffn_fixup(Frame& F, int layer) {
    const int gt = F.vcu * 512 + F.tid, NGT = F.G * 512;
    const float* cw = F.in[I_FCW] + (size_t)layer * 3 * FF; const float* cb = F.in[I_FCB] + (size_t)layer * FF;
    const float* ghead = (const float*)(F.ws + WS_GHEAD); const float* gtail = (const float*)(F.ws + WS_GTAIL); bf16_t* HBp = (bf16_t*)(F.ws + WS_Z);
    for (int it = gt; it < 30 * 2 * FF; it += NGT) { const int f = it % FF, r = (it / FF) & 1, ti = it / (2 * FF); const int pm = ti + 1 + (ti >= 15 ? 1 : 0);
        const float g0 = ghead[((size_t)pm * 2 + 0) * (2 * FF) + f], t0 = gtail[((size_t)(pm - 1) * 2 + 0) * FF + f], t1 = gtail[((size_t)(pm - 1) * 2 + 1) * FF + f];
        float gc, uu;
        if (r == 0) { gc = cb[f] + cw[f] * t0 + cw[FF + f] * t1 + cw[2 * FF + f] * g0; uu = ghead[((size_t)pm * 2 + 0) * (2 * FF) + FF + f]; }
        else { const float g1 = ghead[((size_t)pm * 2 + 1) * (2 * FF) + f]; gc = cb[f] + cw[f] * t1 + cw[FF + f] * g0 + cw[2 * FF + f] * g1; uu = ghead[((size_t)pm * 2 + 1) * (2 * FF) + FF + f]; }
        HBp[(size_t)(pm * 256 + r) * FF + f] = (bf16_t)f2bf(silu_f(gc) * uu); }
    const float* gus = (const float*)(F.ws + WS_GUS); const float* sbuf = F.in[I_SFF] + (size_t)layer * SB * 2 * FF;
    for (int it = gt; it < MS * FF; it += NGT) { const int f = it % FF, row = it / FF, t = row & 7, b = row >> 3;
        const float x0 = gus[(size_t)row * N_UP + f];
        const float x1 = (t >= 1) ? gus[(size_t)(row - 1) * N_UP + f] : sbuf[((size_t)b * 2 + 1) * FF + f];
        const float x2 = (t >= 2) ? gus[(size_t)(row - 2) * N_UP + f] : sbuf[((size_t)b * 2 + t) * FF + f];
        const float gc = cb[f] + cw[f] * x2 + cw[FF + f] * x1 + cw[2 * FF + f] * x0;
        HBp[(size_t)(MP + row) * FF + f] = (bf16_t)f2bf(silu_f(gc) * gus[(size_t)row * N_UP + FF + f]);
        if (t >= 6) F.out[O_FFS + (((size_t)layer * SB + b) * 2 + (t - 6)) * FF + f] = x0; }
}
}
namespace mk {
__device__ __forceinline__ s16x4 tr_read4(unsigned addr) { s16x4 r; asm volatile("ds_read_b64_tr_b16 %0, %1\n\ts_waitcnt lgkmcnt(0)" : "=&v"(r) : "v"(addr) : "memory"); return r; }

constexpr int ATT_VSTRIDE = 288;
__device__ __forceinline__ void attn_item(Frame& F, const bf16_t* Z, bf16_t* MIX, int item, MK_LAS unsigned char* vt) {
    const int lane = F.lane, qi = lane & 15, g = lane >> 4;
    const int rho = item & 15, blk = (item >> 4) & 15, h = (item >> 8) & 7, b = item >> 11;
    const int t0 = 256 * blk + rho, tq = t0 + 16 * qi;
    const bf16_t* Zb = Z + (size_t)b * SEQ * N_AB;
    bf16x8 qf[4];
#pragma unroll
    for (int s = 0; s < 4; ++s) qf[s] = *(const bf16x8*)(Zb + (size_t)tq * N_AB + h * DH + 32 * s + 8 * g);
    f32x4 o[8];
#pragma unroll
    for (int d = 0; d < 8; ++d) o[d] = (f32x4){0.f, 0.f, 0.f, 0.f};
    float mrun = -1e30f, lrun = 0.f;
    const float sc = 0.08838834764831845f * 1.44269504089f;
    const unsigned vbase = (unsigned)(size_t)vt;
    for (int st = 0; st < 23; ++st) {
        int base, dil, win;
        if (st < 12) { base = t0 - 128 + 32 * st; dil = 1; win = 128; } else if (st < 18) { base = t0 - 512 + 4 * 32 * (st - 12); dil = 4; win = 512; } else { base = t0 - 2048 + 16 * 32 * (st - 18); dil = 16; win = 2048; }
        bf16x8 kf[2][4];
#pragma unroll
        for (int kt = 0; kt < 2; ++kt) { int s = base + dil * (16 * kt + qi); s = s < 0 ? 0 : (s > SEQ - 1 ? SEQ - 1 : s); const bf16_t* kp = Zb + (size_t)s * N_AB + WA + h * DH + 8 * g;
#pragma unroll
            for (int q = 0; q < 4; ++q) kf[kt][q] = *(const bf16x8*)(kp + 32 * q); }
        u32x4 vv[8];
#pragma unroll
        for (int j = 0; j < 8; ++j) { const int c = lane + 64 * j, r = c >> 4, ch = c & 15; int s = base + dil * r; s = s < 0 ? 0 : (s > SEQ - 1 ? SEQ - 1 : s);
            vv[j] = *(const u32x4*)(Zb + (size_t)s * N_AB + 2 * WA + h * DH + 8 * ch); }
#pragma unroll
        for (int j = 0; j < 8; ++j) { const int c = lane + 64 * j, r = c >> 4, ch = c & 15; *(MK_LAS u32x4*)(vt + r * ATT_VSTRIDE + 16 * ch) = vv[j]; }
        f32x4 sv[2];
#pragma unroll
        for (int kt = 0; kt < 2; ++kt) { sv[kt] = (f32x4){0.f, 0.f, 0.f, 0.f};
#pragma unroll
            for (int q = 0; q < 4; ++q) sv[kt] = __builtin_amdgcn_mfma_f32_16x16x32_bf16(kf[kt][q], qf[q], sv[kt], 0, 0, 0); }
        float mx = -1e30f; bool val[2][4];
#pragma unroll
        for (int kt = 0; kt < 2; ++kt)
#pragma unroll
            for (int e = 0; e < 4; ++e) { const int s = base + dil * (16 * kt + 4 * g + e); const int dist = tq - s; val[kt][e] = (s >= 0) && (dist >= 0) && (dist <= win);
                sv[kt][e] = val[kt][e] ? sv[kt][e] * sc : -1e30f; mx = fmaxf(mx, sv[kt][e]); }
        mx = fmaxf(mx, SHX(mx, 16)); mx = fmaxf(mx, SHX(mx, 32));
        const float mnew = fmaxf(mrun, mx), alpha = fast_exp2(mrun - mnew); mrun = mnew;
        float ps = 0.f; float p[2][4];
#pragma unroll
        for (int kt = 0; kt < 2; ++kt)
#pragma unroll
            for (int e = 0; e < 4; ++e) { p[kt][e] = val[kt][e] ? fast_exp2(sv[kt][e] - mnew) : 0.f; ps += p[kt][e]; }
        lrun = lrun * alpha + ps;
        union { bf16x8 v; unsigned u[4]; } pf; pf.u[0] = cvt_pk_bf16(p[0][0], p[0][1]); pf.u[1] = cvt_pk_bf16(p[0][2], p[0][3]); pf.u[2] = cvt_pk_bf16(p[1][0], p[1][1]); pf.u[3] = cvt_pk_bf16(p[1][2], p[1][3]);
        LDS_WAIT();
        asm volatile("" ::: "memory");
        const int q4 = qi >> 2, p4 = qi & 3;
#pragma unroll
        for (int d = 0; d < 8; ++d) { const unsigned a0 = vbase + (4 * g + q4) * ATT_VSTRIDE + (16 * d + 4 * p4) * 2, a1 = a0 + 16 * ATT_VSTRIDE;
            union { bf16x8 v; s16x4 h[2]; } vf; vf.h[0] = tr_read4(a0); vf.h[1] = tr_read4(a1);
            o[d] = o[d] * alpha; o[d] = __builtin_amdgcn_mfma_f32_16x16x32_bf16(vf.v, pf.v, o[d], 0, 0, 0); }
        asm volatile("" ::: "memory");
    }
    lrun += SHX(lrun, 16); lrun += SHX(lrun, 32);
    const float inv = fast_rcp(lrun);
    bf16_t* op = MIX + ((size_t)b * SEQ + tq) * D + h * DH + 4 * g;
#pragma unroll
    for (int d = 0; d < 8; ++d) { u32x2 w; w.x = cvt_pk_bf16(o[d][0] * inv, o[d][1] * inv); w.y = cvt_pk_bf16(o[d][2] * inv, o[d][3] * inv); *(u32x2*)(op + 16 * d) = w; }
}

__device__ __forceinline__ void sattn_item(Frame& F, int i, int item) {
    const int lane = F.lane, li = lane & 15, g = lane >> 4; const int h = item & 7, t = (item >> 3) & 7, b = item >> 6; const int row = b * 8 + t;
    const float* zs = (const float*)(F.ws + WS_ZS); const float* cache = F.in[I_KV] + (size_t)(i * SB + b) * LA * 2 * WA; const float* kvn = F.out + O_KVS + (size_t)(i * SB + b) * ST * 2 * WA;
    float q[8]; { const f32x4 a = *(const f32x4*)(zs + (size_t)row * N_CD + h * DH + 8 * li), c = *(const f32x4*)(zs + (size_t)row * N_CD + h * DH + 8 * li + 4);
#pragma unroll
        for (int j = 0; j < 4; ++j) { q[j] = a[j]; q[4 + j] = c[j]; } }
    float m = -1e30f, l = 0.f, acc[8];
#pragma unroll
    for (int j = 0; j < 8; ++j) acc[j] = 0.f;
    const float sc = 0.08838834764831845f;
    for (int kk = g; kk < 3 * 129; kk += 4) { const int grp = kk / 129, j = kk - grp * 129; const int dil = grp == 0 ? 1 : (grp == 1 ? 4 : 16); const int idx = LA + t - dil * j;
        const float* kp = (idx < LA) ? cache + ((size_t)idx * 2) * WA + h * DH + 8 * li : kvn + ((size_t)(idx - LA) * 2) * WA + h * DH + 8 * li;
        const f32x4 k0 = *(const f32x4*)kp, k1 = *(const f32x4*)(kp + 4), v0 = *(const f32x4*)(kp + WA), v1 = *(const f32x4*)(kp + WA + 4);
        float s = (q[0] * k0[0] + q[1] * k0[1]) + (q[2] * k0[2] + q[3] * k0[3]) + (q[4] * k1[0] + q[5] * k1[1]) + (q[6] * k1[2] + q[7] * k1[3]);
        s += SHX(s, 1); s += SHX(s, 2); s += SHX(s, 4); s += SHX(s, 8); s *= sc;
        const float mn = fmaxf(m, s), al = fast_exp(m - mn), pw = fast_exp(s - mn); l = l * al + pw; m = mn;
#pragma unroll
        for (int jj = 0; jj < 4; ++jj) { acc[jj] = acc[jj] * al + pw * v0[jj]; acc[4 + jj] = acc[4 + jj] * al + pw * v1[jj]; } }
    float mm = fmaxf(m, SHX(m, 16)); mm = fmaxf(mm, SHX(mm, 32)); const float f = fast_exp(m - mm); l *= f; l += SHX(l, 16); l += SHX(l, 32);
#pragma unroll
    for (int j = 0; j < 8; ++j) { acc[j] *= f; acc[j] += SHX(acc[j], 16); acc[j] += SHX(acc[j], 32); }
    if (g == 0) { const float inv = fast_rcp(l); u32x4 w; w.x = pk2(acc[0] * inv, acc[1] * inv); w.y = pk2(acc[2] * inv, acc[3] * inv); w.z = pk2(acc[4] * inv, acc[5] * inv); w.w = pk2(acc[6] * inv, acc[7] * inv);
        *(u32x4*)((bf16_t*)(F.ws + WS_MIX) + (size_t)(MP + row) * D + h * DH + 8 * li) = w; }
}

constexpr int LRU_SEG = 256, LRU_NSEG = SEQ / LRU_SEG;
__device__ __forceinline__ void lru_unit(Frame& F, int i, int unit, const bf16_t* Z, bf16_t* MIX) {
    const int seg = unit & 15, hB = (unit >> 4) & 7, b = unit >> 7; const int tid = F.tid, lane = F.lane, w = F.wave, fr = lane & 15, g = lane >> 4;
    MK_LAS float* xc = (MK_LAS float*)F.lds; constexpr int LDX = 132;
    const int ch0 = hB * 128; const int c = ch0 + 16 * w + fr;
    bf16_t* CB = (bf16_t*)(F.ws + WS_SC); float* SUM = (float*)(F.ws + WS_LG);
    const bf16_t* Wl = (const bf16_t*)(F.ws + WS_WLRU) + (size_t)((i * 8 + hB) * 2) * 128 * 128;
    bf16x8 wf[2][4];
#pragma unroll
    for (int gt = 0; gt < 2; ++gt)
#pragma unroll
        for (int s = 0; s < 4; ++s) wf[gt][s] = *(const bf16x8*)(Wl + ((size_t)gt * 128 + 16 * w + fr) * 128 + 32 * s + 8 * g);
    const float ba = F.in[I_LBA][i * WB + c], bx = F.in[I_LBX][i * WB + c]; const float lam = F.in[I_LLAM][i * WB + c];
    const float dk = -8.0f * softplus_acc(-lam);
    const int sc8 = 8 * (tid & 15), stl = tid >> 4;
    float cwv[4][8], cbv[8];
#pragma unroll
    for (int j = 0; j < 8; ++j) { cbv[j] = F.in[I_LCB][i * WB + ch0 + sc8 + j];
#pragma unroll
        for (int tp = 0; tp < 4; ++tp) cwv[tp][j] = F.in[I_LCW][((size_t)i * 4 + tp) * WB + ch0 + sc8 + j]; }
    float hcar = 0.f, pcar = 1.f;
    const bf16_t* Zb = Z + (size_t)b * SEQ * N_AB;
    for (int ck = 0; ck < LRU_SEG / 128; ++ck) { const int tb = seg * LRU_SEG + 128 * ck;
#pragma unroll
        for (int ps = 0; ps < 4; ++ps) { const int tl = stl + 32 * ps, t = tb + tl; float a[8];
#pragma unroll
            for (int j = 0; j < 8; ++j) a[j] = cbv[j];
#pragma unroll
            for (int tp = 0; tp < 4; ++tp) { const int tt = t - 3 + tp; if (tt >= 0) { const u32x4 v = *(const u32x4*)(Zb + (size_t)tt * N_AB + 3 * WA + ch0 + sc8);
                    a[0] += cwv[tp][0] * bflo(v.x); a[1] += cwv[tp][1] * bfhi(v.x); a[2] += cwv[tp][2] * bflo(v.y); a[3] += cwv[tp][3] * bfhi(v.y);
                    a[4] += cwv[tp][4] * bflo(v.z); a[5] += cwv[tp][5] * bfhi(v.z); a[6] += cwv[tp][6] * bflo(v.w); a[7] += cwv[tp][7] * bfhi(v.w); } }
            *(MK_LAS f32x4*)(xc + tl * LDX + sc8) = (f32x4){a[0], a[1], a[2], a[3]}; *(MK_LAS f32x4*)(xc + tl * LDX + sc8 + 4) = (f32x4){a[4], a[5], a[6], a[7]}; }
        LDS_WAIT(); __syncthreads();
#pragma unroll 2
        for (int mt = 0; mt < 8; ++mt) {
            float gbv[4];
#pragma unroll
            for (int e = 0; e < 4; ++e) gbv[e] = bf2f(Zb[(size_t)(tb + 16 * mt + 4 * g + e) * N_AB + 3 * WA + WB + c]);
            f32x4 cr = (f32x4){0.f, 0.f, 0.f, 0.f}, ci = (f32x4){0.f, 0.f, 0.f, 0.f};
#pragma unroll
            for (int s = 0; s < 4; ++s) { const MK_LAS float* xp = xc + (16 * mt + fr) * LDX + 32 * s + 8 * g; const f32x4 x0 = *(const MK_LAS f32x4*)xp, x1 = *(const MK_LAS f32x4*)(xp + 4);
                union { bf16x8 v; unsigned u[4]; } af; af.u[0] = cvt_pk_bf16(x0[0], x0[1]); af.u[1] = cvt_pk_bf16(x0[2], x0[3]); af.u[2] = cvt_pk_bf16(x1[0], x1[1]); af.u[3] = cvt_pk_bf16(x1[2], x1[3]);
                cr = __builtin_amdgcn_mfma_f32_16x16x32_bf16(af.v, wf[0][s], cr, 0, 0, 0); ci = __builtin_amdgcn_mfma_f32_16x16x32_bf16(af.v, wf[1][s], ci, 0, 0, 0); }
            float P[4], H[4]; float pa = 1.f, hh = 0.f;
#pragma unroll
            for (int e = 0; e < 4; ++e) { const float r = sigmoid_f(cr[e] + ba), ig = sigmoid_f(ci[e] + bx); const float la = dk * r; const float a = fast_exp(la);
                const float xv = xc[(16 * mt + 4 * g + e) * LDX + 16 * w + fr]; const float u = fast_sqrt(one_minus_exp(2.0f * la)) * ig * xv;
                pa = pa * a; hh = a * hh + u; P[e] = pa; H[e] = hh; }
            float ip = pa, ih = hh;
            { const float pp = SHUP(ip, 16), ph = SHUP(ih, 16); if (g >= 1) { ih = ip * ph + ih; ip = ip * pp; } }
            { const float pp = SHUP(ip, 32), ph = SHUP(ih, 32); if (g >= 2) { ih = ip * ph + ih; ip = ip * pp; } }
            float ep = SHUP(ip, 16), eh = SHUP(ih, 16); if (g == 0) { ep = 1.f; eh = 0.f; }
            const float hin = ep * hcar + eh;
            const float pin = pcar * ep;
            const float tot_p = SHL(ip, 48 + fr), tot_h = SHL(ih, 48 + fr);
            hcar = tot_p * hcar + tot_h; pcar = pcar * tot_p;
#pragma unroll
            for (int e = 0; e < 4; ++e) { const float hv = P[e] * hin + H[e]; const size_t row = (size_t)b * SEQ + tb + 16 * mt + 4 * g + e; const float ge = gelu_tanh_f(gbv[e]);
                MIX[row * D + WA + c] = (bf16_t)f2bf(hv * ge); CB[row * WB + c] = (bf16_t)f2bf(pin * P[e] * ge); }
        }
        __syncthreads();
    }
    if (g == 0) { float* sp = SUM + ((size_t)((b * 8 + hB) * LRU_NSEG + seg) * 2) * 128 + 16 * w + fr; sp[0] = pcar; sp[128] = hcar; }
}
__device__ __forceinline__ void lru_fix_item(Frame& F, int i, int item) {
    const int tid = F.tid; MK_LAS float* hin = (MK_LAS float*)F.lds;
    const float* SUM = (const float*)(F.ws + WS_LG); const bf16_t* CB = (const bf16_t*)(F.ws + WS_SC); bf16_t* MIX = (bf16_t*)(F.ws + WS_MIX);
    int b, seg, sub; if (item < 240) { b = item / 120; const int r = item % 120; seg = 1 + r / 8; sub = r % 8; } else { b = item - 240; seg = LRU_NSEG; sub = 0; }
    for (int c = tid; c < WB; c += 512) { const int hB = c >> 7, cc = c & 127; float h = 0.f; const float* sp = SUM + ((size_t)((b * 8 + hB) * LRU_NSEG) * 2) * 128 + cc;
        for (int s = 0; s < seg; ++s) h = sp[(size_t)s * 256] * h + sp[(size_t)s * 256 + 128];
        if (item < 240) hin[c] = h; else F.out[O_HP + ((size_t)i * NB + b) * WB + c] = h; }
    LDS_WAIT(); __syncthreads();
    if (item < 240) {
#pragma unroll
        for (int j = 0; j < 8; ++j) { const int gi = tid + 512 * j, tl = gi >> 7, c8 = (gi & 127) * 8; const size_t row = (size_t)b * SEQ + seg * LRU_SEG + 32 * sub + tl;
            const u32x4 cv = *(const u32x4*)(CB + row * WB + c8); u32x4 mv = *(const u32x4*)(MIX + row * D + WA + c8); const f32x4 h0 = *(const MK_LAS f32x4*)(hin + c8), h1 = *(const MK_LAS f32x4*)(hin + c8 + 4);
            mv.x = pk2(bflo(mv.x) + bflo(cv.x) * h0[0], bfhi(mv.x) + bfhi(cv.x) * h0[1]); mv.y = pk2(bflo(mv.y) + bflo(cv.y) * h0[2], bfhi(mv.y) + bfhi(cv.y) * h0[3]);
            mv.z = pk2(bflo(mv.z) + bflo(cv.z) * h1[0], bfhi(mv.z) + bfhi(cv.z) * h1[1]); mv.w = pk2(bflo(mv.w) + bflo(cv.w) * h1[2], bfhi(mv.w) + bfhi(cv.w) * h1[3]);
            *(u32x4*)(MIX + row * D + WA + c8) = mv; } }
    __syncthreads();
}
__device__ __forceinline__ void slru_unit(Frame& F, int i, int unit) {
    const int b = unit >> 3, hB = unit & 7, tid = F.tid; const float* zs = (const float*)(F.ws + WS_ZS);
    MK_LAS float* xc = (MK_LAS float*)F.lds;
    MK_LAS float* gr = xc + 1024;
    MK_LAS float* gi = gr + 1024;
    const int ch0 = hB * 128;
    for (int e = tid; e < 1024; e += 512) { const int cc = e & 127, t = e >> 7; const int c = ch0 + cc; float y = F.in[I_LCB][i * WB + c];
#pragma unroll
        for (int tp = 0; tp < 4; ++tp) { const int tt = t - 3 + tp; const float v = (tt >= 0) ? zs[(size_t)(b * 8 + tt) * N_CD + 3 * WA + c] : F.in[I_SCONV][(((size_t)i * SB + b) * 3 + (tt + 3)) * WB + c];
            y += F.in[I_LCW][((size_t)i * 4 + tp) * WB + c] * v; }
        xc[t * 128 + cc] = y; }
    __syncthreads();
    for (int e = tid; e < 2048; e += 512) { const int cc = e & 127, t = (e >> 7) & 7, gate = e >> 10; const float* W = F.in[gate ? I_LWX : I_LWA] + (size_t)(i * 8 + hB) * 128 * 128; float s = 0.f;
        for (int k = 0; k < 128; ++k) s += xc[t * 128 + k] * W[(size_t)k * 128 + cc];
        const int c = ch0 + cc; s += F.in[gate ? I_LBX : I_LBA][i * WB + c]; (gate ? gi : gr)[t * 128 + cc] = sigmoid_f(s); }
    __syncthreads();
    if (tid < 128) { const int cc = tid, c = ch0 + cc; const float lam = F.in[I_LLAM][i * WB + c]; const float spl = softplus_acc(-lam);
        float h = F.in[I_SH][((size_t)i * SB + b) * WB + c];
        for (int t = 0; t < 8; ++t) { const float la = -8.0f * gr[t * 128 + cc] * spl, a = fast_exp(la); const float u = fast_sqrt(one_minus_exp(2.0f * la)) * gi[t * 128 + cc] * xc[t * 128 + cc];
            h = a * h + u; const float gb = zs[(size_t)(b * 8 + t) * N_CD + 3 * WA + WB + c];
            const float ge = gelu_tanh_f(gb);
            ((bf16_t*)(F.ws + WS_MIX))[(size_t)(MP + b * 8 + t) * D + WA + c] = (bf16_t)f2bf(h * ge); }
        F.out[O_HS + ((size_t)i * SB + b) * WB + c] = h; }
    __syncthreads();
}

template <int WHAT  > __device__ __forceinline__ void mixer_ab(Frame& F, int i, int qid) {
    const bf16_t* Z = (const bf16_t*)(F.ws + WS_Z); bf16_t* MIX = (bf16_t*)(F.ws + WS_MIX);
    constexpr int N_LRU = 256, N_SLRU = 64, N_SATT = 64, N_ATT = 512, N_ALL = N_LRU + N_SLRU + N_SATT + N_ATT;
    for (;;) { const int u = q_next(F, qid); if (u >= N_ALL) break;
        if (WHAT == 1 && u < N_LRU + N_SLRU + N_SATT) continue; if (WHAT == 2 && u >= N_LRU) break;
        if (u < N_LRU) lru_unit(F, i, u, Z, MIX);
        else if (u < N_LRU + N_SLRU) slru_unit(F, i, u - N_LRU);
        else if (u < N_LRU + N_SLRU + N_SATT) sattn_item(F, i, (u - N_LRU - N_SLRU) * 8 + F.wave);
        else attn_item(F, Z, MIX, (u - N_LRU - N_SLRU - N_SATT) * 8 + F.wave, F.lds + F.wave * (32 * ATT_VSTRIDE)); }
}
__device__ __forceinline__ void mixer_ab_fix(Frame& F, int i, int qid) { for (;;) { const int u = q_next(F, qid); if (u >= 242) break; lru_fix_item(F, i, u); } }
}
namespace mk {
struct GlaCfg { int H, V, qcol, kcol, vcol, gcol, lgld, mixcol; const float* lg; const float* gain; bf16_t* sc; };
__device__ __forceinline__ GlaCfg gla_cfg(Frame& F, int i, int kind) {
    GlaCfg c;
    if (kind == 0) { c.H = HC; c.V = DVC; c.qcol = ZC_QC; c.kcol = ZC_KC; c.vcol = ZC_IC; c.gcol = ZC_GC; c.lgld = 1024; c.mixcol = 0; c.lg = (const float*)(F.ws + WS_LG); c.gain = F.in[I_HGN] + i * DVC; c.sc = (bf16_t*)(F.ws + WS_SC); }
    else { c.H = HD_; c.V = DVD; c.qcol = ZC_QD; c.kcol = ZC_KD; c.vcol = ZC_VD; c.gcol = ZC_RD; c.lgld = 512; c.mixcol = 1024; c.lg = (const float*)(F.ws + WS_LG) + (size_t)MP * 1024; c.gain = F.in[I_GLN] + i * DVD; c.sc = (bf16_t*)(F.ws + WS_SC) + (size_t)NB * HC * NCHUNK * DVC * 128; }
    return c;
}
__device__ __forceinline__ void x2_unit(Frame& F, int i, int unit) {
    const int kind = unit >> 7; const int u = unit & 127; const GlaCfg c = gla_cfg(F, i, kind);
    const int nvs = c.V / 16; const int vs = u % nvs, hd = (u / nvs) % c.H, b = u / (nvs * c.H);
    const int lane = F.lane, w = F.wave, fr = lane & 15, g = lane >> 4;
    const bf16_t* Z = (const bf16_t*)(F.ws + WS_Z) + (size_t)b * SEQ * N_CDZ; const float* LG = c.lg + (size_t)b * SEQ * c.lgld + hd * 128 + 16 * w + fr;
    const bf16_t* Kp = Z + c.kcol + hd * 128 + 16 * w + fr; const bf16_t* Vp = Z + c.vcol + hd * c.V + 16 * vs + fr;
    bf16_t* SCp = c.sc + ((size_t)(b * c.H + hd) * NCHUNK) * c.V * 128 + (size_t)(16 * vs + fr) * 128 + 16 * w + 4 * g;
    f32x4 S = (f32x4){0.f, 0.f, 0.f, 0.f};
    float nlg[2][8]; unsigned short nkv[2][8], nvv[2][8];
#pragma unroll
    for (int ks = 0; ks < 2; ++ks)
#pragma unroll
        for (int j = 0; j < 8; ++j) { const size_t t = 32 * ks + 8 * g + j; nlg[ks][j] = LG[t * c.lgld]; nkv[ks][j] = Kp[t * N_CDZ]; nvv[ks][j] = Vp[t * N_CDZ]; }
#pragma unroll 1
    for (int ck = 0; ck < NCHUNK; ++ck) {
        float lg[2][8]; unsigned short kv[2][8], vv[2][8];
#pragma unroll
        for (int ks = 0; ks < 2; ++ks)
#pragma unroll
            for (int j = 0; j < 8; ++j) { lg[ks][j] = nlg[ks][j]; kv[ks][j] = nkv[ks][j]; vv[ks][j] = nvv[ks][j]; }
        if (ck + 1 < NCHUNK) { const size_t t0 = 64 * (ck + 1) + 8 * g;
            auto pl = launder(LG + t0 * c.lgld); auto pk = launder(Kp + t0 * N_CDZ); auto pv = launder(Vp + t0 * N_CDZ);
#pragma unroll
            for (int ks = 0; ks < 2; ++ks) {
#pragma unroll
                for (int j = 0; j < 8; ++j) { nlg[ks][j] = pl[(size_t)j * c.lgld]; nkv[ks][j] = pk[(size_t)j * N_CDZ]; nvv[ks][j] = pv[(size_t)j * N_CDZ]; }
                pl = launder(pl + (size_t)32 * c.lgld); pk = launder(pk + (size_t)32 * N_CDZ); pv = launder(pv + (size_t)32 * N_CDZ); } }
        { u32x2 wv; wv.x = cvt_pk_bf16(S[0], S[1]); wv.y = cvt_pk_bf16(S[2], S[3]); *(u32x2*)(SCp + (size_t)ck * c.V * 128) = wv; }
        float tot[2];
#pragma unroll
        for (int ks = 0; ks < 2; ++ks) {
#pragma unroll
            for (int j = 1; j < 8; ++j) lg[ks][j] += lg[ks][j - 1];
            float inc = lg[ks][7];
            { const float p = SHUP(inc, 16); if (g >= 1) inc += p; }
            { const float p = SHUP(inc, 32); if (g >= 2) inc += p; }
            float ex = SHUP(inc, 16); if (g == 0) ex = 0.f;
            tot[ks] = SHL(inc, 48 + fr);
#pragma unroll
            for (int j = 0; j < 8; ++j) lg[ks][j] += ex + (ks ? tot[0] : 0.f);
        }
        const float blast = tot[0] + tot[1];
        union { bf16x8 v; unsigned u[4]; } af[2], bf[2];
#pragma unroll
        for (int ks = 0; ks < 2; ++ks) { float kd[8];
#pragma unroll
            for (int j = 0; j < 8; ++j) kd[j] = bf2f(kv[ks][j]) * fast_exp(blast - lg[ks][j]);
#pragma unroll
            for (int j = 0; j < 4; ++j) { af[ks].u[j] = cvt_pk_bf16(kd[2 * j], kd[2 * j + 1]); bf[ks].u[j] = (unsigned)vv[ks][2 * j] | ((unsigned)vv[ks][2 * j + 1] << 16); } }
#pragma unroll
        for (int e = 0; e < 4; ++e) S[e] *= fast_exp(SHL(blast, 4 * g + e));
        S = __builtin_amdgcn_mfma_f32_16x16x32_bf16(af[0].v, bf[0].v, S, 0, 0, 0);
        S = __builtin_amdgcn_mfma_f32_16x16x32_bf16(af[1].v, bf[1].v, S, 0, 0, 0);
    }
    float* so = F.out + (kind == 0 ? O_HGP : O_GLP) + (((size_t)i * NB + b) * c.H + hd) * 128 * c.V + (size_t)(16 * w + 4 * g) * c.V + 16 * vs + fr;
#pragma unroll
    for (int e = 0; e < 4; ++e) so[(size_t)e * c.V] = S[e];
}

template <int V> __device__ __forceinline__ void scd_unit_t(Frame& F, int i, int kind, int b, int hd) {
    constexpr int KQ = 512 / V, KN = 128 / KQ;
    const int tid = F.tid; const float* zs = (const float*)(F.ws + WS_ZS);
    MK_LAS float* sq = (MK_LAS float*)F.lds;
    MK_LAS float* sk = sq + 1024;
    MK_LAS float* sl = sk + 1024;
    MK_LAS float* sv = sl + 1024;
    MK_LAS float* po = sv + 8 * V;
    MK_LAS float* rsd = po + KQ * 8 * V;
    const float* lb = (const float*)(F.ws + WS_LB) + i * 1024;
    for (int e = tid; e < 1024; e += 512) { const int k = e & 127, t = e >> 7; const float* zr = zs + (size_t)(b * 8 + t) * N_CD;
        if (kind == 0) { const float z = zr[ZC_KC + hd * 128 + k], l = lb[hd * 128 + k]; const float sg = sigmoid_f(z); sq[e] = zr[ZC_QC + hd * 128 + k]; sk[e] = (1.0f - l) * (1.0f - sg); sl[e] = l + (1.0f - l) * sg; }
        else { const float x = zr[N_CDZ + hd * 128 + k] + F.in[I_BG][i * 512 + hd * 128 + k]; const float ls = fminf(x, 0.f) - fast_ln(1.0f + fast_exp(-fabsf(x))); sq[e] = zr[ZC_QD + hd * 128 + k] * 0.08838834764831845f; sk[e] = zr[ZC_KD + hd * 128 + k]; sl[e] = fast_exp(ls * 0.0625f); } }
    for (int e = tid; e < 8 * V; e += 512) { const int v = e % V, t = e / V; sv[e] = zs[(size_t)(b * 8 + t) * N_CD + (kind == 0 ? ZC_IC : ZC_VD) + hd * V + v]; }
    __syncthreads();
    const int v = tid % V, kq = tid / V; const float* s0 = F.in[kind == 0 ? I_SHG : I_SGL] + ((((size_t)i * SB + b) * (kind == 0 ? HC : HD_) + hd) * 128) * V;
    float S[KN];
    { auto sp = launder(s0 + (size_t)(kq * KN) * V + v);
#pragma unroll
      for (int kk = 0; kk < KN; ++kk) { S[kk] = *sp; sp = launder(sp + V); } }
    for (int t = 0; t < 8; ++t) { const float vt = sv[t * V + v]; float acc = 0.f;
#pragma unroll
        for (int kk = 0; kk < KN; ++kk) { const int k = kq * KN + kk; S[kk] = sl[t * 128 + k] * S[kk] + sk[t * 128 + k] * vt; acc += sq[t * 128 + k] * S[kk]; }
        po[(kq * 8 + t) * V + v] = acc; }
    float* so = F.out + (kind == 0 ? O_HGS : O_GLS) + ((((size_t)i * SB + b) * (kind == 0 ? HC : HD_) + hd) * 128) * V;
    { auto sp = launder(so + (size_t)(kq * KN) * V + v);
#pragma unroll
      for (int kk = 0; kk < KN; ++kk) { *sp = S[kk]; sp = launder(sp + V); } }
    __syncthreads();
    for (int e = tid; e < 8 * V; e += 512) { float a = 0.f;
#pragma unroll
        for (int q = 0; q < KQ; ++q) a += po[q * 8 * V + e];
        po[e] = a; }
    __syncthreads();
    if (tid < 8) { float s = 0.f; for (int vv = 0; vv < V; ++vv) s += po[tid * V + vv] * po[tid * V + vv]; rsd[tid] = fast_rsq(s * (1.0f / V) + EPS); }
    __syncthreads();
    const float* gain = F.in[kind == 0 ? I_HGN : I_GLN] + i * V;
    for (int e = tid; e < 8 * V; e += 512) { const int vv = e % V, t = e / V; const float gt = zs[(size_t)(b * 8 + t) * N_CD + (kind == 0 ? ZC_GC : ZC_RD) + hd * V + vv];
        const float y = po[e] * rsd[t] * gain[vv] * silu_f(gt);
        ((bf16_t*)(F.ws + WS_MIX))[(size_t)(MP + b * 8 + t) * D + (kind == 0 ? 0 : 1024) + hd * V + vv] = (bf16_t)f2bf(y); }
    __syncthreads();
}
__device__ __forceinline__ void scd_unit(Frame& F, int i, int unit) {
    if (unit < 64) scd_unit_t<DVC>(F, i, 0, unit >> 3, unit & 7); else { const int u = unit - 64; scd_unit_t<DVD>(F, i, 1, u >> 2, u & 3); }
}

template <int V> __device__ __forceinline__ void x3_unit_t(Frame& F, const GlaCfg& c, int b, int hd, int ck) {
    constexpr int LDQ = 272, LDV = 2 * V + 32, LDA = 144;
    constexpr int NT = V / 32;
    MK_LAS unsigned char* QE = F.lds; MK_LAS unsigned char* QH = QE + 64 * LDQ; MK_LAS unsigned char* KH = QH + 64 * LDQ; MK_LAS unsigned char* VT = KH + 64 * LDQ;
    MK_LAS unsigned char* AM = VT + 64 * LDV; MK_LAS float* QT = (MK_LAS float*)(AM + 64 * LDA);
    MK_LAS float* SS = QT + 512;
    const int tid = F.tid, lane = F.lane, w = F.wave, fr = lane & 15, g = lane >> 4; const int tb = 64 * ck;
    const bf16_t* Z = (const bf16_t*)(F.ws + WS_Z) + ((size_t)b * SEQ + tb) * N_CDZ; const float* LG = c.lg + ((size_t)b * SEQ + tb) * c.lgld + hd * 128;
    { const int ch = tid & 127, tq = tid >> 7; float cum[16]; float run = 0.f;
        { auto pl = launder(LG + (size_t)(16 * tq) * c.lgld + ch);
#pragma unroll
          for (int j = 0; j < 16; ++j) { run += *pl; cum[j] = run; pl = launder(pl + c.lgld); } }
        QT[tq * 128 + ch] = run;
        unsigned short qv[16], kv[16];
        { auto pq = launder(Z + (size_t)(16 * tq) * N_CDZ + c.qcol + hd * 128 + ch); const int kdelta = c.kcol - c.qcol;
#pragma unroll
          for (int j = 0; j < 16; ++j) { qv[j] = pq[0]; kv[j] = pq[kdelta]; pq = launder(pq + N_CDZ); } }
        LDS_WAIT(); __syncthreads();
        const float q0 = QT[ch], q1 = QT[128 + ch], q2 = QT[256 + ch]; const float off = tq == 0 ? 0.f : (tq == 1 ? q0 : (tq == 2 ? q0 + q1 : q0 + q1 + q2)); const float bmid = q0 + q1;
#pragma unroll
        for (int j = 0; j < 16; ++j) { const float bb = cum[j] + off; const float qf = bf2f(qv[j]), kf = bf2f(kv[j]); const int t = 16 * tq + j;
            *(MK_LAS unsigned short*)(QE + t * LDQ + 2 * ch) = (unsigned short)f2bf(qf * fast_exp(bb));
            *(MK_LAS unsigned short*)(QH + t * LDQ + 2 * ch) = (unsigned short)f2bf(qf * fast_exp(fminf(bb - bmid, 80.f)));
            *(MK_LAS unsigned short*)(KH + t * LDQ + 2 * ch) = (unsigned short)f2bf(kf * fast_exp(fminf(bmid - bb, 80.f))); }
        constexpr int CPR = V / 8;
        for (int e = tid; e < 64 * CPR; e += 512) { const int t = e / CPR, chk = e % CPR; *(MK_LAS u32x4*)(VT + t * LDV + 16 * chk) = *(const u32x4*)(Z + (size_t)t * N_CDZ + c.vcol + hd * V + 8 * chk); }
    }
    LDS_WAIT(); __syncthreads();
    { const int ti = w >> 1;
#pragma unroll
        for (int jj = 0; jj < 2; ++jj) { const int sj = 2 * (w & 1) + jj; f32x4 a = (f32x4){0.f, 0.f, 0.f, 0.f};
            if (sj <= ti) {
#pragma unroll
                for (int ks = 0; ks < 4; ++ks) { const bf16x8 qa = *(const MK_LAS bf16x8*)(QH + (16 * ti + fr) * LDQ + 64 * ks + 16 * g), kb = *(const MK_LAS bf16x8*)(KH + (16 * sj + fr) * LDQ + 64 * ks + 16 * g);
                    a = __builtin_amdgcn_mfma_f32_16x16x32_bf16(qa, kb, a, 0, 0, 0); } }
#pragma unroll
            for (int e = 0; e < 4; ++e) { const int t = 16 * ti + 4 * g + e, s = 16 * sj + fr; *(MK_LAS unsigned short*)(AM + t * LDA + 2 * s) = (unsigned short)f2bf(s <= t ? a[e] : 0.f); } } }
    LDS_WAIT(); __syncthreads();
    const int mt = w & 3, vh = w >> 2; f32x4 o[NT];
#pragma unroll
    for (int n = 0; n < NT; ++n) o[n] = (f32x4){0.f, 0.f, 0.f, 0.f};
    const unsigned vtb = (unsigned)(size_t)VT; const int q4 = fr >> 2, p4 = fr & 3;
#pragma unroll
    for (int ks = 0; ks < 2; ++ks) { if (32 * ks <= 16 * mt + 15) { const bf16x8 aa = *(const MK_LAS bf16x8*)(AM + (16 * mt + fr) * LDA + 64 * ks + 16 * g);
#pragma unroll
            for (int n = 0; n < NT; ++n) { const int vc = (V / 2) * vh + 16 * n; const unsigned a0 = vtb + (32 * ks + 8 * g + q4) * LDV + (vc + 4 * p4) * 2, a1 = a0 + 4 * LDV;
                union { bf16x8 v; s16x4 h[2]; } vf; vf.h[0] = tr_read4(a0); vf.h[1] = tr_read4(a1);
                o[n] = __builtin_amdgcn_mfma_f32_16x16x32_bf16(aa, vf.v, o[n], 0, 0, 0); } } }
    { const bf16_t* SCp = c.sc + (((size_t)(b * c.H + hd) * NCHUNK + ck) * V) * 128;
#pragma unroll
        for (int ks = 0; ks < 4; ++ks) { const bf16x8 qa = *(const MK_LAS bf16x8*)(QE + (16 * mt + fr) * LDQ + 64 * ks + 16 * g);
#pragma unroll
            for (int n = 0; n < NT; ++n) { const int vc = (V / 2) * vh + 16 * n + fr; const bf16x8 sb = *(const bf16x8*)(SCp + (size_t)vc * 128 + 32 * ks + 8 * g);
                o[n] = __builtin_amdgcn_mfma_f32_16x16x32_bf16(qa, sb, o[n], 0, 0, 0); } } }
    float ss[4];
#pragma unroll
    for (int e = 0; e < 4; ++e) { float s = 0.f;
#pragma unroll
        for (int n = 0; n < NT; ++n) s += o[n][e] * o[n][e];
        s += SHX(s, 1); s += SHX(s, 2); s += SHX(s, 4); s += SHX(s, 8); ss[e] = s; }
    if (fr == 0) {
#pragma unroll
        for (int e = 0; e < 4; ++e) SS[vh * 64 + 16 * mt + 4 * g + e] = ss[e]; }
    LDS_WAIT(); __syncthreads();
    bf16_t* MIX = (bf16_t*)(F.ws + WS_MIX) + ((size_t)b * SEQ + tb) * D + c.mixcol + hd * V;
#pragma unroll
    for (int e = 0; e < 4; ++e) { const int t = 16 * mt + 4 * g + e; const float rs = fast_rsq((SS[t] + SS[64 + t]) * (1.0f / V) + EPS);
#pragma unroll
        for (int n = 0; n < NT; ++n) { const int vc = (V / 2) * vh + 16 * n + fr; const float gt = bf2f(Z[(size_t)t * N_CDZ + c.gcol + hd * V + vc]);
            MIX[(size_t)t * D + vc] = (bf16_t)f2bf(o[n][e] * rs * c.gain[vc] * silu_f(gt)); } }
    __syncthreads();
}
__device__ __forceinline__ void x3_unit(Frame& F, int i, int unit) {
    if (unit < NB * HC * NCHUNK) { const GlaCfg c = gla_cfg(F, i, 0); x3_unit_t<DVC>(F, c, unit / (HC * NCHUNK), (unit / NCHUNK) % HC, unit % NCHUNK); }
    else { const int u = unit - NB * HC * NCHUNK; const GlaCfg c = gla_cfg(F, i, 1); x3_unit_t<DVD>(F, c, u / (HD_ * NCHUNK), (u / NCHUNK) % HD_, u % NCHUNK); }
}
__device__ __forceinline__ void mixer_cd_x2(Frame& F, int i, int qid) {
    for (;;) { const int u = q_next(F, qid); if (u >= 256 + 96) break; if (u < 256) x2_unit(F, i, u); else scd_unit(F, i, u - 256); }
}
__device__ __forceinline__ void mixer_cd_x3(Frame& F, int i, int qid) {
    constexpr int NU = NB * HC * NCHUNK + NB * HD_ * NCHUNK;
    for (;;) { const int u = q_next(F, qid); if (u >= NU) break; x3_unit(F, i, u); }
}
}
namespace mk {
#define PHASE_FRAME(Fp) Frame Fp = F0; asm volatile("" : "+s"(Fp.wave)); Fp.tid = opaque_tid(Fp.wave); Fp.lane = Fp.tid & 63
__device__ __forceinline__ void ffn_part(Frame& F0, const XcdBarrier& bar, int layer) {
    { PHASE_FRAME(F); Gemm g{(const bf16_t*)(F.ws + WS_XB16), (const bf16_t*)(F.ws + WS_WUP + layer * SZ_WUP), MP, N_UP, D}; StaticOrder S; S.init(MP, N_UP, F.G, opaque_bid());
      EpiUp E{(bf16_t*)(F.ws + WS_Z), rss_ptr(F, 2 * layer + 1), F.in[I_FCW] + (size_t)layer * 3 * FF, F.in[I_FCB] + (size_t)layer * FF, (float*)(F.ws + WS_GHEAD), (float*)(F.ws + WS_GTAIL), F.out + O_FFP + (size_t)layer * NB * 2 * FF};
      gemm_phase<EpiUp>(F.lds, g, S, E, F.wave);
#if MK_PROBE == 9
      gemm_phase<EpiUp>(F.lds, g, S, E, F.wave);
#endif
    }
    { PHASE_FRAME(F); const bf16_t* Bt = (const bf16_t*)(F.ws + WS_WUP + layer * SZ_WUP);
      sample_plain(F, Bt, rss_sptr(F, 2 * layer + 1), N_UP, 32 * (N_UP / 256), (float*)(F.ws + WS_GUS), N_UP, true); }
    xcd_barrier(bar, F0.wave);
    { PHASE_FRAME(F); ffn_fixup(F, layer); }
#if MK_PROBE == 10
    xcd_barrier(bar, F0.wave); { PHASE_FRAME(F); ffn_fixup(F, layer); }
#endif
    xcd_barrier(bar, F0.wave);
    { PHASE_FRAME(F); Gemm g{(const bf16_t*)(F.ws + WS_Z), (const bf16_t*)(F.ws + WS_WDN + layer * SZ_WDN), MP, D, FF}; StaticOrder S; S.init(MP, D, F.G, opaque_bid());
      EpiRes E{F.out + O_YP, F.out + O_YP, (bf16_t*)(F.ws + WS_XB16), rss_ptr(F, 2 * layer + 2)};
      gemm_phase<EpiRes>(F.lds, g, S, E, F.wave); }
    { PHASE_FRAME(F); const bf16_t* Bt = (const bf16_t*)(F.ws + WS_WDN + layer * SZ_WDN);
      sample_res(F, (const bf16_t*)(F.ws + WS_Z) + (size_t)MP * FF, Bt, FF, F.out + O_YS, rss_sptr(F, 2 * layer + 2)); }
    xcd_barrier(bar, F0.wave);
}
__device__ __forceinline__ void out_part(Frame& F0, const XcdBarrier& bar, int layer, const bf16_t* Wt) {
    PHASE_FRAME(F);
    Gemm g{(const bf16_t*)(F.ws + WS_MIX), Wt, MP, D, D}; StaticOrder S; S.init(MP, D, F.G, opaque_bid());
    const float* baseP = layer == 0 ? F.in[I_XP] : F.out + O_YP; const float* baseS = layer == 0 ? F.in[I_XS] : F.out + O_YS;
    EpiRes E{baseP, F.out + O_YP, (bf16_t*)(F.ws + WS_XB16), rss_ptr(F, 2 * layer + 1)};
    gemm_phase<EpiRes>(F.lds, g, S, E, F.wave);
    { PHASE_FRAME(F2); sample_res(F2, (const bf16_t*)(F2.ws + WS_MIX) + (size_t)MP * D, Wt, D, baseS, rss_sptr(F2, 2 * layer + 1)); }
    xcd_barrier(bar, F0.wave);
}

__global__ void __launch_bounds__(512, 2) mega_fwd(Args args) {
    extern __shared__ __attribute__((aligned(16))) unsigned char lds_raw[];
    Frame F0; Frame& F = F0; F.lds = (MK_LAS unsigned char*)lds_raw; F.ws = args.ws; F.out = args.out; F.in = args.in; F.ctl = (unsigned*)(args.ws + WS_CTL);
    F.wave = __builtin_amdgcn_readfirstlane((int)threadIdx.x >> 6); asm volatile("" : "+s"(F.wave));
    F.tid = opaque_tid(F.wave); F.lane = F.tid & 63;
    F.G = gridDim.x; { const int bx = opaque_bid(); F.vcu = (F.G % 8 == 0) ? (bx % 8) * (F.G / 8) + bx / 8 : bx; }
    for (int u = F.tid; u < (LDS_BYTES - MISC_OFF) / 4; u += 512) ((MK_LAS unsigned*)(F.lds + MISC_OFF))[u] = 0u;
    __syncthreads();
    const XcdBarrier bar = xcd_barrier_post(F.ctl + CW_BAR, (volatile MK_LAS unsigned*)(F.lds + MISC_OFF), F0.wave);
    p0_prologue(F);
    xcd_barrier(bar, F0.wave);
#if MK_PROBE == 7
    p0_prologue(F); xcd_barrier(bar, F0.wave);
#elif MK_PROBE == 6
    for (int r = 0; r < 32; ++r) xcd_barrier(bar, F0.wave);
#endif
    const int nl = args.nlayers;
    for (int lp = 0; lp < 2; ++lp) {
        { const int layer = 2 * lp, i = lp; if (layer >= nl) break;
          { PHASE_FRAME(F); Gemm g{(const bf16_t*)(F.ws + WS_XB16), (const bf16_t*)(F.ws + WS_WINAB + i * SZ_WINAB), MP, N_AB, D}; StaticOrder S; S.init(MP, N_AB, F.G, opaque_bid());
            EpiInAB E{(bf16_t*)(F.ws + WS_Z), rss_ptr(F, 2 * layer), F.in[I_QN] + i * DH, F.in[I_KN] + i * DH, F.out + O_KVP + (size_t)i * NB * LA * 2 * WA, F.out + O_CONVP + (size_t)i * NB * 3 * WB};
            gemm_phase<EpiInAB>(F.lds, g, S, E, F.wave);
#if MK_PROBE == 8
            gemm_phase<EpiInAB>(F.lds, g, S, E, F.wave);
#endif
          }
          { PHASE_FRAME(F); sample_in_ab(F, i, (const bf16_t*)(F.ws + WS_WINAB + i * SZ_WINAB), rss_sptr(F, 2 * layer)); }
          xcd_barrier(bar, F0.wave);
          { PHASE_FRAME(F); mixer_ab<0>(F, i, 2 * layer); }
          xcd_barrier(bar, F0.wave);
          { PHASE_FRAME(F); mixer_ab_fix(F, i, 2 * layer + 1); }
          xcd_barrier(bar, F0.wave);
#if MK_PROBE == 1
          { PHASE_FRAME(F); mixer_ab<0>(F, i, 16 + 2 * layer); } xcd_barrier(bar, F0.wave);
#elif MK_PROBE == 2
          { PHASE_FRAME(F); mixer_ab<1>(F, i, 16 + 2 * layer); } xcd_barrier(bar, F0.wave);
#elif MK_PROBE == 3
          { PHASE_FRAME(F); mixer_ab<2>(F, i, 16 + 2 * layer); } xcd_barrier(bar, F0.wave);
#endif
          if (args.pad && layer == nl - 1) return;
          out_part(F0, bar, layer, (const bf16_t*)(F.ws + WS_WOUTAB + i * SZ_WOUT));
          ffn_part(F0, bar, layer); }
        { const int layer = 2 * lp + 1, i = lp; if (layer >= nl) break;
          { PHASE_FRAME(F); Gemm g{(const bf16_t*)(F.ws + WS_XB16), (const bf16_t*)(F.ws + WS_WINCD + i * SZ_WINCD), MP, N_CD, D}; StaticOrder S; S.init(MP, N_CD, F.G, opaque_bid());
            EpiInCD E{(bf16_t*)(F.ws + WS_Z), rss_ptr(F, 2 * layer), (const float*)(F.ws + WS_LB) + i * 1024, F.in[I_BG] + i * 512, (float*)(F.ws + WS_LG), (float*)(F.ws + WS_LG) + (size_t)MP * 1024};
            gemm_phase<EpiInCD>(F.lds, g, S, E, F.wave);
#if MK_PROBE == 8
            gemm_phase<EpiInCD>(F.lds, g, S, E, F.wave);
#endif
          }
          { PHASE_FRAME(F); sample_plain(F, (const bf16_t*)(F.ws + WS_WINCD + i * SZ_WINCD), rss_sptr(F, 2 * layer), N_CD, 32 * (N_CD / 256), (float*)(F.ws + WS_ZS), N_CD, false); }
          xcd_barrier(bar, F0.wave);
          { PHASE_FRAME(F); mixer_cd_x2(F, i, 2 * layer); }
          xcd_barrier(bar, F0.wave);
#if MK_PROBE == 4
          { PHASE_FRAME(F); mixer_cd_x2(F, i, 16 + 2 * layer); } xcd_barrier(bar, F0.wave);
#endif
          { PHASE_FRAME(F); mixer_cd_x3(F, i, 2 * layer + 1); }
          xcd_barrier(bar, F0.wave);
#if MK_PROBE == 5
          { PHASE_FRAME(F); mixer_cd_x3(F, i, 16 + 2 * layer + 1); } xcd_barrier(bar, F0.wave);
#endif
          if (args.pad && layer == nl - 1) return;
          out_part(F0, bar, layer, (const bf16_t*)(F.ws + WS_WOUTCD + i * SZ_WOUT));
          ffn_part(F0, bar, layer); }
    }
}

static int g_grid = 0;
inline void launch_mega(void* const* d_in, float* out, unsigned char* ws, int nlayers, hipStream_t stream, int stop_after_mixer = 0) {
    if (g_grid == 0) {
        int dev = 0, cus = 0;
        if (hipGetDevice(&dev) != hipSuccess || hipDeviceGetAttribute(&cus, hipDeviceAttributeMultiprocessorCount, dev) != hipSuccess) { g_grid = -1; return; }
        if (hipFuncSetAttribute((const void*)mega_fwd, hipFuncAttributeMaxDynamicSharedMemorySize, LDS_BYTES) != hipSuccess) { g_grid = -1; return; }
        int per_cu = 0; (void)hipOccupancyMaxActiveBlocksPerMultiprocessor(&per_cu, (const void*)mega_fwd, 512, LDS_BYTES); (void)hipGetLastError();
        g_grid = (per_cu >= 1) ? cus : -1;
    }
    if (g_grid < 0) return;
    (void)hipMemsetAsync(ws + WS_CTL, 0, CTL_BYTES, stream);
    Args a{}; for (int k = 0; k < 32; ++k) a.in[k] = (const float*)d_in[k];
    a.out = out; a.ws = ws; a.nlayers = nlayers; a.pad = stop_after_mixer;
    hipLaunchKernelGGL(mega_fwd, dim3(g_grid), dim3(512), LDS_BYTES, stream, a);
}
}
extern "C" void kernel_launch(void* const* d_in, const int* in_sizes, int n_in, void* d_out, int out_size, void* d_ws, size_t ws_size, hipStream_t stream) {
    if (n_in != 32 || ws_size < mk::WS_END || (size_t)out_size != mk::O_END) return;
    mk::launch_mega(d_in, (float*)d_out, (unsigned char*)d_ws, 4, stream);
}
```

Measured before the change: 5.198 ms.

## Keep residual in bf16 workspace, prefetch in skinny GEMM/attention, restructure weight prologue

```diff
diff --git a/kernel.hip b/kernel.hip
--- a/kernel.hip
+++ b/kernel.hip
@@ -247,7 +247,7 @@
 
 struct EpiRes {
     static constexpr bool PERM = false;
-    const float* base; float* xout; bf16_t* xb16; float* rssp;
+    bf16_t* xb16; float* yout; float* rssp;
     __device__ __forceinline__ void operator()(Acc& acc, const Unit& u, int wr, int wc, int fr, int fq, MK_LAS unsigned char* lds) const {
         asm volatile("" : "+v"(fr), "+v"(fq)); const int lane = fq * 16 + fr;
         const int row0 = u.pm * BM + wr * 64 + fr, col0 = u.pn * BM + wc * 32 + 4 * fq;
@@ -259,8 +259,10 @@
 #pragma unroll
                 for (int bj = 0; bj < 2; ++bj)
 #pragma unroll
-                    for (int n = 0; n < 2; ++n) { const unsigned o = off + bj * HALF + n * 16; const f32x4 v = acc[ai][bj][m][n] + *(const f32x4*)(base + o);
-                        *(f32x4*)(xout + o) = v; u32x2 w; w.x = cvt_pk_bf16(v[0], v[1]); w.y = cvt_pk_bf16(v[2], v[3]); *(u32x2*)(xb16 + o) = w;
+                    for (int n = 0; n < 2; ++n) { const unsigned o = off + bj * HALF + n * 16; const u32x2 xo = *(const u32x2*)(xb16 + o);
+                        const f32x4 v = acc[ai][bj][m][n] + (f32x4){bflo(xo.x), bfhi(xo.x), bflo(xo.y), bfhi(xo.y)};
+                        u32x2 w; w.x = cvt_pk_bf16(v[0], v[1]); w.y = cvt_pk_bf16(v[2], v[3]); *(u32x2*)(xb16 + o) = w;
+                        if (yout) *(f32x4*)(yout + o) = v;
                         ss += (v[0] * v[0] + v[1] * v[1]) + (v[2] * v[2] + v[3] * v[3]); }
                 ss += SHX(ss, 16); ss += SHX(ss, 32);
                 if (fq == 0) P[(ai * HALF + wr * 64 + m * 16 + fr) * 4 + wc] = ss;
@@ -349,6 +351,7 @@
         asm volatile("" : "+v"(fr), "+v"(fq));
         const int lane = fq * 16 + fr; const int row0 = u.pm * BM + wr * 64 + fr; const int c8 = wc * 32 + 8 * fq, cg = u.pn * 128 + c8;
         MK_LAS float* T = (MK_LAS float*)lds;
+        f32x4 w0 = *(const f32x4*)(cw + cg), w1 = *(const f32x4*)(cw + FF + cg), w2 = *(const f32x4*)(cw + 2 * FF + cg), bb = *(const f32x4*)(cb + cg);
 #pragma unroll
         for (int ai = 0; ai < 2; ++ai)
 #pragma unroll
@@ -364,7 +367,7 @@
         const bool first_tile = (u.pm & 15) == 0;
 #pragma unroll
         for (int n = 0; n < 2; ++n) {
-            const f32x4 w0 = *(const f32x4*)(cw + cg + 4 * n), w1 = *(const f32x4*)(cw + FF + cg + 4 * n), w2 = *(const f32x4*)(cw + 2 * FF + cg + 4 * n), bb = *(const f32x4*)(cb + cg + 4 * n);
+            if (n == 1) { w0 = *(const f32x4*)(cw + cg + 4); w1 = *(const f32x4*)(cw + FF + cg + 4); w2 = *(const f32x4*)(cw + 2 * FF + cg + 4); bb = *(const f32x4*)(cb + cg + 4); }
 #pragma unroll
             for (int ai = 0; ai < 2; ++ai) { const int grp = 2 * ai + wr; f32x4 prev1, prev2;
                 if (grp == 0) { prev1 = (f32x4){0.f, 0.f, 0.f, 0.f}; prev2 = prev1; }
@@ -379,10 +382,10 @@
 #pragma unroll
                     for (int j = 0; j < 4; ++j) hv[j] = silu_f(gc[j]) * uu[j];
                     const bool deferred = (grp == 0) && (m == 0) && (fr < 2) && !first_tile;
-                    if (!deferred) { u32x2 w; w.x = cvt_pk_bf16(hv[0], hv[1]); w.y = cvt_pk_bf16(hv[2], hv[3]); *(u32x2*)(HB + (unsigned)row * FF + cg + 4 * n) = w; }
-                    else { float* o = ghead + ((unsigned)u.pm * 2 + fr) * (2 * FF) + cg + 4 * n; *(f32x4*)o = x; *(f32x4*)(o + FF) = uu; }
+                    if (deferred) { float* o = ghead + ((unsigned)u.pm * 2 + fr) * (2 * FF) + cg + 4 * n; *(f32x4*)o = x; *(f32x4*)(o + FF) = uu; }
                     if (grp == 3 && m == 3 && fr >= 14) { *(f32x4*)(gtail + ((unsigned)u.pm * 2 + (fr - 14)) * FF + cg + 4 * n) = x;
                         if ((u.pm & 15) == 15) *(f32x4*)(ffn_out + ((unsigned)(u.pm >> 4) * 2 + (fr - 14)) * FF + cg + 4 * n) = x; }
+                    if (!deferred) { u32x2 w; w.x = cvt_pk_bf16(hv[0], hv[1]); w.y = cvt_pk_bf16(hv[2], hv[3]); *(u32x2*)(HB + (unsigned)row * FF + cg + 4 * n) = w; }
                     asm volatile("" ::: "memory"); } } }
     }
 };
@@ -398,15 +401,25 @@
         for (int b = 0; b < NT; ++b) acc[a][b] = (f32x4){0.f, 0.f, 0.f, 0.f};
     const int fr = lane & 15, g = lane >> 4;
     const bf16_t* ap = A + (size_t)fr * K + 8 * g; const bf16_t* bp = Bt + (size_t)(n0 + fr) * K + 8 * g;
-    for (int ks = wave; ks < K / 32; ks += 8) { bf16x8 a[4], b[NT];
-#pragma unroll
-        for (int mt = 0; mt < 4; ++mt) a[mt] = *(const bf16x8*)(ap + (size_t)(16 * mt) * K + 32 * ks);
-#pragma unroll
-        for (int nt = 0; nt < NT; ++nt) b[nt] = *(const bf16x8*)(bp + (size_t)(16 * nt) * K + 32 * ks);
+    bf16x8 a[4], b[NT], a2[4], b2[NT];
+    if (wave < K / 32) {
+#pragma unroll
+        for (int mt = 0; mt < 4; ++mt) a[mt] = *(const bf16x8*)(ap + (size_t)(16 * mt) * K + 32 * wave);
+#pragma unroll
+        for (int nt = 0; nt < NT; ++nt) b[nt] = *(const bf16x8*)(bp + (size_t)(16 * nt) * K + 32 * wave); }
+    for (int ks = wave; ks < K / 32; ks += 8) { const int kn = (ks + 8 < K / 32) ? ks + 8 : ks;
+#pragma unroll
+        for (int mt = 0; mt < 4; ++mt) a2[mt] = *(const bf16x8*)(ap + (size_t)(16 * mt) * K + 32 * kn);
+#pragma unroll
+        for (int nt = 0; nt < NT; ++nt) b2[nt] = *(const bf16x8*)(bp + (size_t)(16 * nt) * K + 32 * kn);
 #pragma unroll
         for (int mt = 0; mt < 4; ++mt)
 #pragma unroll
-            for (int nt = 0; nt < NT; ++nt) acc[mt][nt] = __builtin_amdgcn_mfma_f32_16x16x32_bf16(a[mt], b[nt], acc[mt][nt], 0, 0, 0); }
+            for (int nt = 0; nt < NT; ++nt) acc[mt][nt] = __builtin_amdgcn_mfma_f32_16x16x32_bf16(a[mt], b[nt], acc[mt][nt], 0, 0, 0);
+#pragma unroll
+        for (int mt = 0; mt < 4; ++mt) a[mt] = a2[mt];
+#pragma unroll
+        for (int nt = 0; nt < NT; ++nt) b[nt] = b2[nt]; }
     MK_LAS float* slab = red + (wave & 3) * SLAB;
     if (wave < 4) {
 #pragma unroll
@@ -453,36 +466,51 @@
     return *slot;
 }
 
-__device__ __forceinline__ void p0_item(const float* W, int K, int ldw, int n_src0, bf16_t* WT, int n_dst0, int k0, const float* gain, MK_LAS float* scr, int lane) {
-#pragma unroll 8
-    for (int i = 0; i < 32; ++i) { const int kk = 2 * i + (lane >> 5); const float gv = gain ? gain[k0 + kk] : 1.0f; scr[kk * 33 + (lane & 31)] = W[(size_t)(k0 + kk) * ldw + n_src0 + (lane & 31)] * gv; }
-    LDS_WAIT(); asm volatile("" ::: "memory");
-    const int c = lane & 7;
-#pragma unroll
-    for (int j = 0; j < 4; ++j) { const int n = (lane >> 3) + 8 * j; const MK_LAS float* s = scr + (8 * c) * 33 + n;
-        u32x4 o; o.x = pk2(s[0 * 33], s[1 * 33]); o.y = pk2(s[2 * 33], s[3 * 33]); o.z = pk2(s[4 * 33], s[5 * 33]); o.w = pk2(s[6 * 33], s[7 * 33]);
-        *(u32x4*)(WT + (size_t)(n_dst0 + n) * K + k0 + 8 * c) = o; }
-    LDS_WAIT(); asm volatile("" ::: "memory");
+struct P0Item { const float* W; bf16_t* WT; const float* gain; int K, ldw, n0, k0, upmap; };
+__device__ __forceinline__ P0Item p0_decode(Frame& F, int it) {
+    constexpr int I_AB = 32 * 20, I_O = 32 * 8, I_CD = 32 * 28, I_UP = 32 * 43, I_DN = 86 * 8;
+    constexpr int PER_PAIR = I_AB + I_O + I_CD + I_O, PER_LAYER = I_UP + I_DN;
+    P0Item p; int r = it; p.upmap = 0; p.gain = nullptr;
+    if (r < 2 * PER_PAIR) { const int i = r / PER_PAIR; r -= i * PER_PAIR;
+        if (r < I_AB) { p.W = F.in[I_WINAB] + (size_t)i * D * N_AB; p.WT = (bf16_t*)(F.ws + WS_WINAB + i * SZ_WINAB); p.gain = F.in[I_NMIX] + (2 * i) * D; p.K = D; p.ldw = N_AB; p.k0 = 64 * (r / 20); p.n0 = 256 * (r % 20); return p; } r -= I_AB;
+        if (r < I_O) { p.W = F.in[I_WOUTAB] + (size_t)i * D * D; p.WT = (bf16_t*)(F.ws + WS_WOUTAB + i * SZ_WOUT); p.K = D; p.ldw = D; p.k0 = 64 * (r / 8); p.n0 = 256 * (r % 8); return p; } r -= I_O;
+        if (r < I_CD) { p.W = F.in[I_WINCD] + (size_t)i * D * N_CD_SRC; p.WT = (bf16_t*)(F.ws + WS_WINCD + i * SZ_WINCD); p.gain = F.in[I_NMIX] + (2 * i + 1) * D; p.K = D; p.ldw = N_CD_SRC; p.k0 = 64 * (r / 28); p.n0 = 256 * (r % 28); return p; } r -= I_CD;
+        p.W = F.in[I_WOUTCD] + (size_t)i * D * D; p.WT = (bf16_t*)(F.ws + WS_WOUTCD + i * SZ_WOUT); p.K = D; p.ldw = D; p.k0 = 64 * (r / 8); p.n0 = 256 * (r % 8); return p; }
+    r -= 2 * PER_PAIR; const int l = r / PER_LAYER; r -= l * PER_LAYER;
+    if (r < I_UP) { p.W = F.in[I_WUP] + (size_t)l * D * N_UP; p.WT = (bf16_t*)(F.ws + WS_WUP + l * SZ_WUP); p.gain = F.in[I_NFFN] + l * D; p.K = D; p.ldw = N_UP; p.k0 = 64 * (r / 43); p.n0 = 256 * (r % 43); p.upmap = 1; return p; } r -= I_UP;
+    p.W = F.in[I_WDN] + (size_t)l * FF * D; p.WT = (bf16_t*)(F.ws + WS_WDN + l * SZ_WDN); p.K = FF; p.ldw = D; p.k0 = 64 * (r / 8); p.n0 = 256 * (r % 8); return p;
+}
+__device__ __forceinline__ void p0_load(const P0Item& p, int wave, int lane, f32x4 (&v)[8]) {
+    const float* src = p.W + (size_t)(p.k0 + 8 * wave) * p.ldw + p.n0 + 4 * lane;
+#pragma unroll
+    for (int r = 0; r < 8; ++r) v[r] = *(const f32x4*)(src + (size_t)r * p.ldw);
+}
+__device__ __forceinline__ void p0_store(const P0Item& p, int tid, int wave, int lane, f32x4 (&v)[8], MK_LAS unsigned char* img) {
+    if (p.gain) {
+#pragma unroll
+        for (int r = 0; r < 8; ++r) v[r] = v[r] * p.gain[p.k0 + 8 * wave + r]; }
+#pragma unroll
+    for (int j = 0; j < 4; ++j) { u32x4 o; o.x = pk2(v[0][j], v[1][j]); o.y = pk2(v[2][j], v[3][j]); o.z = pk2(v[4][j], v[5][j]); o.w = pk2(v[6][j], v[7][j]);
+        *(MK_LAS u32x4*)(img + (4 * lane + j) * 144 + 16 * wave) = o; }
+    LDS_WAIT(); __syncthreads();
+#pragma unroll
+    for (int q = 0; q < 4; ++q) { const int n = (tid >> 3) + 64 * q, ch = tid & 7; const int c = p.n0 + n; int drow = c;
+        if (p.upmap) { const int cc = c < FF ? c : c - FF; drow = (cc >> 7) * 256 + (cc & 127) + (c < FF ? 0 : 128); }
+        *(u32x4*)(p.WT + (size_t)drow * p.K + p.k0 + 8 * ch) = *(const MK_LAS u32x4*)(img + n * 144 + 16 * ch); }
 }
 __device__ __forceinline__ void p0_prologue(Frame& F) {
-    MK_LAS float* scr = (MK_LAS float*)(F.lds + F.wave * 16384);
     const int gw = F.vcu * 8 + F.wave, NGW = F.G * 8; const int lane = F.lane;
-    constexpr int I_AB = 32 * 160, I_O = 32 * 64, I_CD = 32 * 224, I_UP = 32 * 344, I_DN = 86 * 64;
-    constexpr int PER_PAIR = I_AB + I_O + I_CD + I_O, PER_LAYER = I_UP + I_DN, NITEMS = 2 * PER_PAIR + 4 * PER_LAYER;
-    for (int it = gw; it < NITEMS; it += NGW) {
-        int r = it;
-        if (r < 2 * PER_PAIR) { const int i = r / PER_PAIR; r -= i * PER_PAIR;
-            if (r < I_AB) { const int kb = r / 160, nb = r % 160; p0_item(F.in[I_WINAB] + (size_t)i * D * N_AB, D, N_AB, 32 * nb, (bf16_t*)(F.ws + WS_WINAB + i * SZ_WINAB), 32 * nb, 64 * kb, F.in[I_NMIX] + (2 * i) * D, scr, lane); continue; } r -= I_AB;
-            if (r < I_O) { const int kb = r / 64, nb = r % 64; p0_item(F.in[I_WOUTAB] + (size_t)i * D * D, D, D, 32 * nb, (bf16_t*)(F.ws + WS_WOUTAB + i * SZ_WOUT), 32 * nb, 64 * kb, nullptr, scr, lane); continue; } r -= I_O;
-            if (r < I_CD) { const int kb = r / 224, nb = r % 224; p0_item(F.in[I_WINCD] + (size_t)i * D * N_CD_SRC, D, N_CD_SRC, 32 * nb, (bf16_t*)(F.ws + WS_WINCD + i * SZ_WINCD), 32 * nb, 64 * kb, F.in[I_NMIX] + (2 * i + 1) * D, scr, lane); continue; } r -= I_CD;
-            { const int kb = r / 64, nb = r % 64; p0_item(F.in[I_WOUTCD] + (size_t)i * D * D, D, D, 32 * nb, (bf16_t*)(F.ws + WS_WOUTCD + i * SZ_WOUT), 32 * nb, 64 * kb, nullptr, scr, lane); continue; }
-        }
-        r -= 2 * PER_PAIR; const int l = r / PER_LAYER; r -= l * PER_LAYER;
-        if (r < I_UP) { const int kb = r / 344, nb = r % 344; const int tile = nb >> 3, j32 = nb & 7;
-            const int nsrc = (j32 < 4) ? tile * 128 + 32 * j32 : FF + tile * 128 + 32 * (j32 - 4);
-            p0_item(F.in[I_WUP] + (size_t)l * D * N_UP, D, N_UP, nsrc, (bf16_t*)(F.ws + WS_WUP + l * SZ_WUP), 32 * nb, 64 * kb, F.in[I_NFFN] + l * D, scr, lane); continue; } r -= I_UP;
-        { const int kb = r / 64, nb = r % 64; p0_item(F.in[I_WDN] + (size_t)l * FF * D, FF, D, 32 * nb, (bf16_t*)(F.ws + WS_WDN + l * SZ_WDN), 32 * nb, 64 * kb, nullptr, scr, lane); }
-    }
+    constexpr int NITEMS = 2 * (32 * 20 + 32 * 8 + 32 * 28 + 32 * 8) + 4 * (32 * 43 + 86 * 8);
+    { f32x4 va[8], vb[8]; int it = F.vcu; P0Item pa, pb; MK_LAS unsigned char* img0 = F.lds; MK_LAS unsigned char* img1 = F.lds + 40960;
+      if (it < NITEMS) { pa = p0_decode(F, it); p0_load(pa, F.wave, lane, va); }
+      while (it < NITEMS) {
+          const int it1 = it + F.G; if (it1 < NITEMS) { pb = p0_decode(F, it1); p0_load(pb, F.wave, lane, vb); }
+          p0_store(pa, F.tid, F.wave, lane, va, img0);
+          if (it1 >= NITEMS) break;
+          const int it2 = it1 + F.G; if (it2 < NITEMS) { pa = p0_decode(F, it2); p0_load(pa, F.wave, lane, va); }
+          p0_store(pb, F.tid, F.wave, lane, vb, img1);
+          it = it2; }
+      __syncthreads(); }
     const int gt = F.vcu * 512 + F.tid, NGT = F.G * 512;
     for (int it = gt; it < 2 * 512 * (D / 8); it += NGT) { const int k8 = it % (D / 8), n = (it / (D / 8)) % 512, i = it / (512 * (D / 8));
         const float* W = F.in[I_WINCD] + (size_t)i * D * N_CD_SRC; const float* g2 = F.in[I_WG2] + (size_t)i * 16 * 512; const float* gn = F.in[I_NMIX] + (2 * i + 1) * D; float v[8];
@@ -550,14 +578,15 @@
         __syncthreads();
     }
 }
-__device__ __forceinline__ void sample_res(Frame& F, const bf16_t* A, const bf16_t* Wt, int K, const float* base, float* rss_next) {
+__device__ __forceinline__ void sample_res(Frame& F, const bf16_t* A, const bf16_t* Wt, int K, float* yout, float* rss_next) {
     MK_LAS float* red = (MK_LAS float*)F.lds; int s0, sstep; sample_units_range(F, 256, D / 16, s0, sstep);
-    float* xout = F.out + O_YS; bf16_t* xb = (bf16_t*)(F.ws + WS_XB16) + (size_t)MP * D;
+    bf16_t* xb = (bf16_t*)(F.ws + WS_XB16) + (size_t)MP * D;
     for (int su = s0; su < D / 16; su += sstep) {
         sgemm_tile<1>(red, A, Wt, K, 16 * su, F.wave, F.lane);
         const int lane = F.lane; const int row = F.tid >> 3, c2 = 2 * (F.tid & 7); const size_t o = (size_t)row * D + 16 * su + c2;
-        const float v0 = base[o] + sred4<1>(red, row, c2), v1 = base[o + 1] + sred4<1>(red, row, c2 + 1);
-        xout[o] = v0; xout[o + 1] = v1; *(unsigned*)(xb + o) = pk2(v0, v1);
+        const unsigned xo = *(const unsigned*)(xb + o);
+        const float v0 = bflo(xo) + sred4<1>(red, row, c2), v1 = bfhi(xo) + sred4<1>(red, row, c2 + 1);
+        *(unsigned*)(xb + o) = pk2(v0, v1); if (yout) { yout[o] = v0; yout[o + 1] = v1; }
         float ss = v0 * v0 + v1 * v1; ss += SHX(ss, 1); ss += SHX(ss, 2); ss += SHX(ss, 4);
         if ((F.tid & 7) == 0) rss_next[(size_t)row * 128 + su] = ss;
         __syncthreads();
@@ -588,6 +617,60 @@
 __device__ __forceinline__ s16x4 tr_read4(unsigned addr) { s16x4 r; asm volatile("ds_read_b64_tr_b16 %0, %1\n\ts_waitcnt lgkmcnt(0)" : "=&v"(r) : "v"(addr) : "memory"); return r; }
 
 constexpr int ATT_VSTRIDE = 288;
+__device__ __forceinline__ void att_seg(int st, int t0, int& base, int& dil, int& win) {
+    if (st < 12) { base = t0 - 128 + 32 * st; dil = 1; win = 128; } else if (st < 18) { base = t0 - 512 + 4 * 32 * (st - 12); dil = 4; win = 512; } else { base = t0 - 2048 + 16 * 32 * (st - 18); dil = 16; win = 2048; }
+}
+__device__ __forceinline__ void att_load(const bf16_t* Zb, int h, int base, int dil, int lane, bf16x8 (&kf)[2][4], u32x4 (&vv)[8]) {
+    const int qi = lane & 15, g = lane >> 4;
+#pragma unroll
+    for (int kt = 0; kt < 2; ++kt) { int s = base + dil * (16 * kt + qi); s = s < 0 ? 0 : (s > SEQ - 1 ? SEQ - 1 : s); const bf16_t* kp = Zb + (size_t)s * N_AB + WA + h * DH + 8 * g;
+#pragma unroll
+        for (int q = 0; q < 4; ++q) kf[kt][q] = *(const bf16x8*)(kp + 32 * q); }
+#pragma unroll
+    for (int j = 0; j < 8; ++j) { const int c = lane + 64 * j, r = c >> 4, ch = c & 15; int s = base + dil * r; s = s < 0 ? 0 : (s > SEQ - 1 ? SEQ - 1 : s);
+        vv[j] = *(const u32x4*)(Zb + (size_t)s * N_AB + 2 * WA + h * DH + 8 * ch); }
+}
+struct AttState { f32x4 o[8]; float mrun, lrun; };
+__device__ __forceinline__ void attn_step(AttState& A, const bf16_t* Zb, int h, int t0, int tq, int st, int lane, MK_LAS unsigned char* vt, unsigned trb, const bf16x8 (&qf)[4],
+                                          bf16x8 (&kf)[2][4], u32x4 (&vv)[8], bf16x8 (&kn)[2][4], u32x4 (&vn)[8]) {
+    const int g = lane >> 4; const float sc = 0.08838834764831845f * 1.44269504089f;
+    int base, dil, win; att_seg(st, t0, base, dil, win);
+#pragma unroll
+    for (int j = 0; j < 8; ++j) { const int c = lane + 64 * j, r = c >> 4, ch = c & 15; *(MK_LAS u32x4*)(vt + r * ATT_VSTRIDE + 16 * ch) = vv[j]; }
+    { int nb, nd, nw; att_seg(st + 1 < 23 ? st + 1 : st, t0, nb, nd, nw); att_load(Zb, h, nb, nd, lane, kn, vn); }
+    f32x4 sv[2];
+#pragma unroll
+    for (int kt = 0; kt < 2; ++kt) { sv[kt] = (f32x4){0.f, 0.f, 0.f, 0.f};
+#pragma unroll
+        for (int q = 0; q < 4; ++q) sv[kt] = __builtin_amdgcn_mfma_f32_16x16x32_bf16(kf[kt][q], qf[q], sv[kt], 0, 0, 0); }
+    float mx = -1e30f; bool val[2][4];
+#pragma unroll
+    for (int kt = 0; kt < 2; ++kt)
+#pragma unroll
+        for (int e = 0; e < 4; ++e) { const int s = base + dil * (16 * kt + 4 * g + e); const int dist = tq - s; val[kt][e] = (s >= 0) && (dist >= 0) && (dist <= win);
+            sv[kt][e] = val[kt][e] ? sv[kt][e] * sc : -1e30f; mx = fmaxf(mx, sv[kt][e]); }
+    mx = fmaxf(mx, SHX(mx, 16)); mx = fmaxf(mx, SHX(mx, 32));
+    const float mnew = fmaxf(A.mrun, mx), alpha = fast_exp2(A.mrun - mnew); A.mrun = mnew;
+    float ps = 0.f; float p[2][4];
+#pragma unroll
+    for (int kt = 0; kt < 2; ++kt)
+#pragma unroll
+        for (int e = 0; e < 4; ++e) { p[kt][e] = val[kt][e] ? fast_exp2(sv[kt][e] - mnew) : 0.f; ps += p[kt][e]; }
+    A.lrun = A.lrun * alpha + ps;
+    union { bf16x8 v; unsigned u[4]; } pf; pf.u[0] = cvt_pk_bf16(p[0][0], p[0][1]); pf.u[1] = cvt_pk_bf16(p[0][2], p[0][3]); pf.u[2] = cvt_pk_bf16(p[1][0], p[1][1]); pf.u[3] = cvt_pk_bf16(p[1][2], p[1][3]);
+    s16x4 t0a, t1a, t2a, t3a, t4a, t5a, t6a, t7a, t0b, t1b, t2b, t3b, t4b, t5b, t6b, t7b;
+    asm volatile("s_waitcnt lgkmcnt(0)\n\t"
+                 "ds_read_b64_tr_b16 %0, %16\n\tds_read_b64_tr_b16 %1, %16 offset:32\n\tds_read_b64_tr_b16 %2, %16 offset:64\n\tds_read_b64_tr_b16 %3, %16 offset:96\n\t"
+                 "ds_read_b64_tr_b16 %4, %16 offset:128\n\tds_read_b64_tr_b16 %5, %16 offset:160\n\tds_read_b64_tr_b16 %6, %16 offset:192\n\tds_read_b64_tr_b16 %7, %16 offset:224\n\t"
+                 "ds_read_b64_tr_b16 %8, %16 offset:4608\n\tds_read_b64_tr_b16 %9, %16 offset:4640\n\tds_read_b64_tr_b16 %10, %16 offset:4672\n\tds_read_b64_tr_b16 %11, %16 offset:4704\n\t"
+                 "ds_read_b64_tr_b16 %12, %16 offset:4736\n\tds_read_b64_tr_b16 %13, %16 offset:4768\n\tds_read_b64_tr_b16 %14, %16 offset:4800\n\tds_read_b64_tr_b16 %15, %16 offset:4832\n\t"
+                 "s_waitcnt lgkmcnt(0)"
+                 : "=&v"(t0a), "=&v"(t1a), "=&v"(t2a), "=&v"(t3a), "=&v"(t4a), "=&v"(t5a), "=&v"(t6a), "=&v"(t7a), "=&v"(t0b), "=&v"(t1b), "=&v"(t2b), "=&v"(t3b), "=&v"(t4b), "=&v"(t5b), "=&v"(t6b), "=&v"(t7b)
+                 : "v"(trb) : "memory");
+#define ATT_PV(d, ta, tb) { union { bf16x8 v; s16x4 hh[2]; } vf; vf.hh[0] = ta; vf.hh[1] = tb; A.o[d] = A.o[d] * alpha; A.o[d] = __builtin_amdgcn_mfma_f32_16x16x32_bf16(vf.v, pf.v, A.o[d], 0, 0, 0); }
+    ATT_PV(0, t0a, t0b) ATT_PV(1, t1a, t1b) ATT_PV(2, t2a, t2b) ATT_PV(3, t3a, t3b) ATT_PV(4, t4a, t4b) ATT_PV(5, t5a, t5b) ATT_PV(6, t6a, t6b) ATT_PV(7, t7a, t7b)
+#undef ATT_PV
+}
 __device__ __forceinline__ void attn_item(Frame& F, const bf16_t* Z, bf16_t* MIX, int item, MK_LAS unsigned char* vt) {
     const int lane = F.lane, qi = lane & 15, g = lane >> 4;
     const int rho = item & 15, blk = (item >> 4) & 15, h = (item >> 8) & 7, b = item >> 11;
@@ -596,60 +679,22 @@
     bf16x8 qf[4];
 #pragma unroll
     for (int s = 0; s < 4; ++s) qf[s] = *(const bf16x8*)(Zb + (size_t)tq * N_AB + h * DH + 32 * s + 8 * g);
-    f32x4 o[8];
-#pragma unroll
-    for (int d = 0; d < 8; ++d) o[d] = (f32x4){0.f, 0.f, 0.f, 0.f};
-    float mrun = -1e30f, lrun = 0.f;
-    const float sc = 0.08838834764831845f * 1.44269504089f;
+    AttState A;
+#pragma unroll
+    for (int d = 0; d < 8; ++d) A.o[d] = (f32x4){0.f, 0.f, 0.f, 0.f};
+    A.mrun = -1e30f; A.lrun = 0.f;
     const unsigned vbase = (unsigned)(size_t)vt;
-    for (int st = 0; st < 23; ++st) {
-        int base, dil, win;
-        if (st < 12) { base = t0 - 128 + 32 * st; dil = 1; win = 128; } else if (st < 18) { base = t0 - 512 + 4 * 32 * (st - 12); dil = 4; win = 512; } else { base = t0 - 2048 + 16 * 32 * (st - 18); dil = 16; win = 2048; }
-        bf16x8 kf[2][4];
-#pragma unroll
-        for (int kt = 0; kt < 2; ++kt) { int s = base + dil * (16 * kt + qi); s = s < 0 ? 0 : (s > SEQ - 1 ? SEQ - 1 : s); const bf16_t* kp = Zb + (size_t)s * N_AB + WA + h * DH + 8 * g;
-#pragma unroll
-            for (int q = 0; q < 4; ++q) kf[kt][q] = *(const bf16x8*)(kp + 32 * q); }
-        u32x4 vv[8];
-#pragma unroll
-        for (int j = 0; j < 8; ++j) { const int c = lane + 64 * j, r = c >> 4, ch = c & 15; int s = base + dil * r; s = s < 0 ? 0 : (s > SEQ - 1 ? SEQ - 1 : s);
-            vv[j] = *(const u32x4*)(Zb + (size_t)s * N_AB + 2 * WA + h * DH + 8 * ch); }
-#pragma unroll
-        for (int j = 0; j < 8; ++j) { const int c = lane + 64 * j, r = c >> 4, ch = c & 15; *(MK_LAS u32x4*)(vt + r * ATT_VSTRIDE + 16 * ch) = vv[j]; }
-        f32x4 sv[2];
-#pragma unroll
-        for (int kt = 0; kt < 2; ++kt) { sv[kt] = (f32x4){0.f, 0.f, 0.f, 0.f};
-#pragma unroll
-            for (int q = 0; q < 4; ++q) sv[kt] = __builtin_amdgcn_mfma_f32_16x16x32_bf16(kf[kt][q], qf[q], sv[kt], 0, 0, 0); }
-        float mx = -1e30f; bool val[2][4];
-#pragma unroll
-        for (int kt = 0; kt < 2; ++kt)
-#pragma unroll
-            for (int e = 0; e < 4; ++e) { const int s = base + dil * (16 * kt + 4 * g + e); const int dist = tq - s; val[kt][e] = (s >= 0) && (dist >= 0) && (dist <= win);
-                sv[kt][e] = val[kt][e] ? sv[kt][e] * sc : -1e30f; mx = fmaxf(mx, sv[kt][e]); }
-        mx = fmaxf(mx, SHX(mx, 16)); mx = fmaxf(mx, SHX(mx, 32));
-        const float mnew = fmaxf(mrun, mx), alpha = fast_exp2(mrun - mnew); mrun = mnew;
-        float ps = 0.f; float p[2][4];
-#pragma unroll
-        for (int kt = 0; kt < 2; ++kt)
-#pragma unroll
-            for (int e = 0; e < 4; ++e) { p[kt][e] = val[kt][e] ? fast_exp2(sv[kt][e] - mnew) : 0.f; ps += p[kt][e]; }
-        lrun = lrun * alpha + ps;
-        union { bf16x8 v; unsigned u[4]; } pf; pf.u[0] = cvt_pk_bf16(p[0][0], p[0][1]); pf.u[1] = cvt_pk_bf16(p[0][2], p[0][3]); pf.u[2] = cvt_pk_bf16(p[1][0], p[1][1]); pf.u[3] = cvt_pk_bf16(p[1][2], p[1][3]);
-        LDS_WAIT();
-        asm volatile("" ::: "memory");
-        const int q4 = qi >> 2, p4 = qi & 3;
-#pragma unroll
-        for (int d = 0; d < 8; ++d) { const unsigned a0 = vbase + (4 * g + q4) * ATT_VSTRIDE + (16 * d + 4 * p4) * 2, a1 = a0 + 16 * ATT_VSTRIDE;
-            union { bf16x8 v; s16x4 h[2]; } vf; vf.h[0] = tr_read4(a0); vf.h[1] = tr_read4(a1);
-            o[d] = o[d] * alpha; o[d] = __builtin_amdgcn_mfma_f32_16x16x32_bf16(vf.v, pf.v, o[d], 0, 0, 0); }
-        asm volatile("" ::: "memory");
-    }
-    lrun += SHX(lrun, 16); lrun += SHX(lrun, 32);
+    const unsigned trb = vbase + (4 * g + (qi >> 2)) * ATT_VSTRIDE + (4 * (qi & 3)) * 2;
+    bf16x8 k0[2][4], k1[2][4]; u32x4 v0[8], v1[8];
+    { int base, dil, win; att_seg(0, t0, base, dil, win); att_load(Zb, h, base, dil, lane, k0, v0); }
+#pragma unroll 1
+    for (int st = 0; st < 22; st += 2) { attn_step(A, Zb, h, t0, tq, st, lane, vt, trb, qf, k0, v0, k1, v1); attn_step(A, Zb, h, t0, tq, st + 1, lane, vt, trb, qf, k1, v1, k0, v0); }
+    attn_step(A, Zb, h, t0, tq, 22, lane, vt, trb, qf, k0, v0, k1, v1);
+    float lrun = A.lrun; lrun += SHX(lrun, 16); lrun += SHX(lrun, 32);
     const float inv = fast_rcp(lrun);
     bf16_t* op = MIX + ((size_t)b * SEQ + tq) * D + h * DH + 4 * g;
 #pragma unroll
-    for (int d = 0; d < 8; ++d) { u32x2 w; w.x = cvt_pk_bf16(o[d][0] * inv, o[d][1] * inv); w.y = cvt_pk_bf16(o[d][2] * inv, o[d][3] * inv); *(u32x2*)(op + 16 * d) = w; }
+    for (int d = 0; d < 8; ++d) { u32x2 w; w.x = cvt_pk_bf16(A.o[d][0] * inv, A.o[d][1] * inv); w.y = cvt_pk_bf16(A.o[d][2] * inv, A.o[d][3] * inv); *(u32x2*)(op + 16 * d) = w; }
 }
 
 __device__ __forceinline__ void sattn_item(Frame& F, int i, int item) {
@@ -662,14 +707,19 @@
 #pragma unroll
     for (int j = 0; j < 8; ++j) acc[j] = 0.f;
     const float sc = 0.08838834764831845f;
-    for (int kk = g; kk < 3 * 129; kk += 4) { const int grp = kk / 129, j = kk - grp * 129; const int dil = grp == 0 ? 1 : (grp == 1 ? 4 : 16); const int idx = LA + t - dil * j;
-        const float* kp = (idx < LA) ? cache + ((size_t)idx * 2) * WA + h * DH + 8 * li : kvn + ((size_t)(idx - LA) * 2) * WA + h * DH + 8 * li;
-        const f32x4 k0 = *(const f32x4*)kp, k1 = *(const f32x4*)(kp + 4), v0 = *(const f32x4*)(kp + WA), v1 = *(const f32x4*)(kp + WA + 4);
-        float s = (q[0] * k0[0] + q[1] * k0[1]) + (q[2] * k0[2] + q[3] * k0[3]) + (q[4] * k1[0] + q[5] * k1[1]) + (q[6] * k1[2] + q[7] * k1[3]);
-        s += SHX(s, 1); s += SHX(s, 2); s += SHX(s, 4); s += SHX(s, 8); s *= sc;
-        const float mn = fmaxf(m, s), al = fast_exp(m - mn), pw = fast_exp(s - mn); l = l * al + pw; m = mn;
-#pragma unroll
-        for (int jj = 0; jj < 4; ++jj) { acc[jj] = acc[jj] * al + pw * v0[jj]; acc[4 + jj] = acc[4 + jj] * al + pw * v1[jj]; } }
+    for (int kb = g; kb < 3 * 129; kb += 16) {
+        f32x4 kq[4][2], vq[4][2]; bool ok[4];
+#pragma unroll
+        for (int u = 0; u < 4; ++u) { const int kk = kb + 4 * u; ok[u] = kk < 3 * 129; const int k2 = ok[u] ? kk : 0; const int grp = k2 / 129, j = k2 - grp * 129; const int dil = grp == 0 ? 1 : (grp == 1 ? 4 : 16); const int idx = LA + t - dil * j;
+            const float* kp = (idx < LA) ? cache + ((size_t)idx * 2) * WA + h * DH + 8 * li : kvn + ((size_t)(idx - LA) * 2) * WA + h * DH + 8 * li;
+            kq[u][0] = *(const f32x4*)kp; kq[u][1] = *(const f32x4*)(kp + 4); vq[u][0] = *(const f32x4*)(kp + WA); vq[u][1] = *(const f32x4*)(kp + WA + 4); }
+#pragma unroll
+        for (int u = 0; u < 4; ++u) { const f32x4 k0 = kq[u][0], k1 = kq[u][1], v0 = vq[u][0], v1 = vq[u][1];
+            float s = (q[0] * k0[0] + q[1] * k0[1]) + (q[2] * k0[2] + q[3] * k0[3]) + (q[4] * k1[0] + q[5] * k1[1]) + (q[6] * k1[2] + q[7] * k1[3]);
+            s += SHX(s, 1); s += SHX(s, 2); s += SHX(s, 4); s += SHX(s, 8); s *= sc;
+            if (ok[u]) { const float mn = fmaxf(m, s), al = fast_exp(m - mn), pw = fast_exp(s - mn); l = l * al + pw; m = mn;
+#pragma unroll
+                for (int jj = 0; jj < 4; ++jj) { acc[jj] = acc[jj] * al + pw * v0[jj]; acc[4 + jj] = acc[4 + jj] * al + pw * v1[jj]; } } } }
     float mm = fmaxf(m, SHX(m, 16)); mm = fmaxf(mm, SHX(mm, 32)); const float f = fast_exp(m - mm); l *= f; l += SHX(l, 16); l += SHX(l, 32);
 #pragma unroll
     for (int j = 0; j < 8; ++j) { acc[j] *= f; acc[j] += SHX(acc[j], 16); acc[j] += SHX(acc[j], 32); }
@@ -794,7 +844,7 @@
         else if (u < N_LRU + N_SLRU + N_SATT) sattn_item(F, i, (u - N_LRU - N_SLRU) * 8 + F.wave);
         else attn_item(F, Z, MIX, (u - N_LRU - N_SLRU - N_SATT) * 8 + F.wave, F.lds + F.wave * (32 * ATT_VSTRIDE)); }
 }
-__device__ __forceinline__ void mixer_ab_fix(Frame& F, int i, int qid) { for (;;) { const int u = q_next(F, qid); if (u >= 242) break; lru_fix_item(F, i, u); } }
+__device__ __forceinline__ void mixer_ab_fix(Frame& F, int i, int qid) { (void)qid; for (int u = F.vcu; u < 242; u += F.G) lru_fix_item(F, i, u); }
 }
 namespace mk {
 struct GlaCfg { int H, V, qcol, kcol, vcol, gcol, lgld, mixcol; const float* lg; const float* gain; bf16_t* sc; };
@@ -990,17 +1040,19 @@
 }
 __device__ __forceinline__ void mixer_cd_x3(Frame& F, int i, int qid) {
     constexpr int NU = NB * HC * NCHUNK + NB * HD_ * NCHUNK;
-    for (;;) { const int u = q_next(F, qid); if (u >= NU) break; x3_unit(F, i, u); }
+    (void)qid; for (int u = F.vcu; u < NU; u += F.G) x3_unit(F, i, u);
 }
 }
 namespace mk {
 #define PHASE_FRAME(Fp) Frame Fp = F0; asm volatile("" : "+s"(Fp.wave)); Fp.tid = opaque_tid(Fp.wave); Fp.lane = Fp.tid & 63
-__device__ __forceinline__ void ffn_part(Frame& F0, const XcdBarrier& bar, int layer) {
+__device__ __forceinline__ void ffn_part(Frame& F0, const XcdBarrier& bar, int layer, bool last) {
     { PHASE_FRAME(F); Gemm g{(const bf16_t*)(F.ws + WS_XB16), (const bf16_t*)(F.ws + WS_WUP + layer * SZ_WUP), MP, N_UP, D}; StaticOrder S; S.init(MP, N_UP, F.G, opaque_bid());
       EpiUp E{(bf16_t*)(F.ws + WS_Z), rss_ptr(F, 2 * layer + 1), F.in[I_FCW] + (size_t)layer * 3 * FF, F.in[I_FCB] + (size_t)layer * FF, (float*)(F.ws + WS_GHEAD), (float*)(F.ws + WS_GTAIL), F.out + O_FFP + (size_t)layer * NB * 2 * FF};
       gemm_phase<EpiUp>(F.lds, g, S, E, F.wave);
 #if MK_PROBE == 9
       gemm_phase<EpiUp>(F.lds, g, S, E, F.wave);
+#elif MK_PROBE == 19
+      xcd_barrier(bar, F0.wave); gemm_phase<EpiUp>(F.lds, g, S, E, F.wave);
 #endif
     }
     { PHASE_FRAME(F); const bf16_t* Bt = (const bf16_t*)(F.ws + WS_WUP + layer * SZ_WUP);
@@ -1012,19 +1064,25 @@
 #endif
     xcd_barrier(bar, F0.wave);
     { PHASE_FRAME(F); Gemm g{(const bf16_t*)(F.ws + WS_Z), (const bf16_t*)(F.ws + WS_WDN + layer * SZ_WDN), MP, D, FF}; StaticOrder S; S.init(MP, D, F.G, opaque_bid());
-      EpiRes E{F.out + O_YP, F.out + O_YP, (bf16_t*)(F.ws + WS_XB16), rss_ptr(F, 2 * layer + 2)};
-      gemm_phase<EpiRes>(F.lds, g, S, E, F.wave); }
+      EpiRes E{(bf16_t*)(F.ws + WS_XB16), last ? F.out + O_YP : nullptr, rss_ptr(F, 2 * layer + 2)};
+      gemm_phase<EpiRes>(F.lds, g, S, E, F.wave);
+#if MK_PROBE == 12
+      { EpiRes E2{(bf16_t*)(F.ws + WS_LG), nullptr, (float*)(F.ws + WS_LG + 104 * MiB)}; gemm_phase<EpiRes>(F.lds, g, S, E2, F.wave); }
+#endif
+    }
     { PHASE_FRAME(F); const bf16_t* Bt = (const bf16_t*)(F.ws + WS_WDN + layer * SZ_WDN);
-      sample_res(F, (const bf16_t*)(F.ws + WS_Z) + (size_t)MP * FF, Bt, FF, F.out + O_YS, rss_sptr(F, 2 * layer + 2)); }
+      sample_res(F, (const bf16_t*)(F.ws + WS_Z) + (size_t)MP * FF, Bt, FF, last ? F.out + O_YS : nullptr, rss_sptr(F, 2 * layer + 2)); }
     xcd_barrier(bar, F0.wave);
 }
 __device__ __forceinline__ void out_part(Frame& F0, const XcdBarrier& bar, int layer, const bf16_t* Wt) {
     PHASE_FRAME(F);
     Gemm g{(const bf16_t*)(F.ws + WS_MIX), Wt, MP, D, D}; StaticOrder S; S.init(MP, D, F.G, opaque_bid());
-    const float* baseP = layer == 0 ? F.in[I_XP] : F.out + O_YP; const float* baseS = layer == 0 ? F.in[I_XS] : F.out + O_YS;
-    EpiRes E{baseP, F.out + O_YP, (bf16_t*)(F.ws + WS_XB16), rss_ptr(F, 2 * layer + 1)};
+    EpiRes E{(bf16_t*)(F.ws + WS_XB16), nullptr, rss_ptr(F, 2 * layer + 1)};
     gemm_phase<EpiRes>(F.lds, g, S, E, F.wave);
-    { PHASE_FRAME(F2); sample_res(F2, (const bf16_t*)(F2.ws + WS_MIX) + (size_t)MP * D, Wt, D, baseS, rss_sptr(F2, 2 * layer + 1)); }
+#if MK_PROBE == 11
+    { EpiRes E2{(bf16_t*)(F.ws + WS_LG), nullptr, (float*)(F.ws + WS_LG + 104 * MiB)}; gemm_phase<EpiRes>(F.lds, g, S, E2, F.wave); }
+#endif
+    { PHASE_FRAME(F2); sample_res(F2, (const bf16_t*)(F2.ws + WS_MIX) + (size_t)MP * D, Wt, D, nullptr, rss_sptr(F2, 2 * layer + 1)); }
     xcd_barrier(bar, F0.wave);
 }
 
@@ -1052,12 +1110,21 @@
             gemm_phase<EpiInAB>(F.lds, g, S, E, F.wave);
 #if MK_PROBE == 8
             gemm_phase<EpiInAB>(F.lds, g, S, E, F.wave);
+#elif MK_PROBE == 18
+            xcd_barrier(bar, F0.wave); gemm_phase<EpiInAB>(F.lds, g, S, E, F.wave);
 #endif
           }
           { PHASE_FRAME(F); sample_in_ab(F, i, (const bf16_t*)(F.ws + WS_WINAB + i * SZ_WINAB), rss_sptr(F, 2 * layer)); }
           xcd_barrier(bar, F0.wave);
           { PHASE_FRAME(F); mixer_ab<0>(F, i, 2 * layer); }
           xcd_barrier(bar, F0.wave);
+#if MK_PROBE == 21
+          { PHASE_FRAME(F); mixer_ab<0>(F, i, 16 + 2 * layer); } xcd_barrier(bar, F0.wave);
+#elif MK_PROBE == 22
+          { PHASE_FRAME(F); mixer_ab<1>(F, i, 16 + 2 * layer); } xcd_barrier(bar, F0.wave);
+#elif MK_PROBE == 23
+          { PHASE_FRAME(F); mixer_ab<2>(F, i, 16 + 2 * layer); } xcd_barrier(bar, F0.wave);
+#endif
           { PHASE_FRAME(F); mixer_ab_fix(F, i, 2 * layer + 1); }
           xcd_barrier(bar, F0.wave);
 #if MK_PROBE == 1
@@ -1069,13 +1136,15 @@
 #endif
           if (args.pad && layer == nl - 1) return;
           out_part(F0, bar, layer, (const bf16_t*)(F.ws + WS_WOUTAB + i * SZ_WOUT));
-          ffn_part(F0, bar, layer); }
+          ffn_part(F0, bar, layer, layer == nl - 1); }
         { const int layer = 2 * lp + 1, i = lp; if (layer >= nl) break;
           { PHASE_FRAME(F); Gemm g{(const bf16_t*)(F.ws + WS_XB16), (const bf16_t*)(F.ws + WS_WINCD + i * SZ_WINCD), MP, N_CD, D}; StaticOrder S; S.init(MP, N_CD, F.G, opaque_bid());
             EpiInCD E{(bf16_t*)(F.ws + WS_Z), rss_ptr(F, 2 * layer), (const float*)(F.ws + WS_LB) + i * 1024, F.in[I_BG] + i * 512, (float*)(F.ws + WS_LG), (float*)(F.ws + WS_LG) + (size_t)MP * 1024};
             gemm_phase<EpiInCD>(F.lds, g, S, E, F.wave);
 #if MK_PROBE == 8
             gemm_phase<EpiInCD>(F.lds, g, S, E, F.wave);
+#elif MK_PROBE == 18
+            xcd_barrier(bar, F0.wave); gemm_phase<EpiInCD>(F.lds, g, S, E, F.wave);
 #endif
           }
           { PHASE_FRAME(F); sample_plain(F, (const bf16_t*)(F.ws + WS_WINCD + i * SZ_WINCD), rss_sptr(F, 2 * layer), N_CD, 32 * (N_CD / 256), (float*)(F.ws + WS_ZS), N_CD, false); }
@@ -1092,7 +1161,7 @@
 #endif
           if (args.pad && layer == nl - 1) return;
           out_part(F0, bar, layer, (const bf16_t*)(F.ws + WS_WOUTCD + i * SZ_WOUT));
-          ffn_part(F0, bar, layer); }
+          ffn_part(F0, bar, layer, layer == nl - 1); }
     }
 }
 
```

Result: faster. 4.652 ms (-10.5%).
